# Kernel optimization log

Hardware: AMD Instinct MI355X
Metric: run time of the kernel (lower is better)

Reference implementation:

```python
"""Two layers of a hybrid diffusion / flow-matching backbone over latent tokens.

Each layer: adaLN-modulated pre-RMSNorm, then ONE combined input projection whose
columns are partitioned among three parallel head groups that all read the same
normalised input:
  A) chunked spatial-gating MLP (gMLP style, 4 heads, bidirectional 128x128 mixing per chunk)
  B) multi-scale centred pooling mixer (PoolFormer style, 4 channel groups, windows 2/4/8/16)
  C) multi-head latent attention (DeepSeek-V3 style, low-rank q / kv, decoupled rotary key,
     2-D axial rotary on latent tokens, QK-norm)
The three outputs are concatenated over head groups into ONE output projection, followed
by an adaLN-modulated SwiGLU FFN. Context tokens are an un-noised prefix that shares
all layer weights, is modulated by c_ctx, and reads only context tokens; latent queries
attend in one softmax over all latent keys plus all context keys.

Inputs : x (BATCH, SEQ, D_MODEL), c (BATCH, D_MODEL), ctx (BATCH, CTX_LEN, D_MODEL),
         c_ctx (D_MODEL,), per-layer parameters stacked on a leading DEPTH axis.
Output : latent stream (BATCH, SEQ, D_MODEL).
"""
import jax, jax.numpy as jnp
from jax import lax

D_MODEL = 1024
BATCH = 4
SEQ = 4096
DEPTH = 2

CTX_LEN = 256
GRID_W = 64
CHUNK = 128
Q_BLOCK = 128
W_A = D_MODEL // 4
A_HEADS = 4
A_HEAD_DIM = W_A // A_HEADS
W_B = D_MODEL // 4
POOL_WINDOWS = (2, 4, 8, 16)
B_GROUP = W_B // len(POOL_WINDOWS)
V_DIM = 64
W_C = D_MODEL // 2
MLA_HEADS = W_C // V_DIM
QK_NOPE = 64
QK_ROPE = 32
QK_HEAD = QK_NOPE + QK_ROPE
Q_RANK = 256
KV_RANK = 128
D_MIX = W_A + W_B + W_C
SPLIT_POINTS = (2 * W_A, 2 * W_A + W_B, 2 * W_A + W_B + Q_RANK, 2 * W_A + W_B + Q_RANK + KV_RANK)
D_IN = 2 * W_A + W_B + Q_RANK + KV_RANK + QK_ROPE
D_FF = -(-8 * D_MODEL // (3 * 256)) * 256
ROPE_BASE = 10000.0
EPS = 1e-6
N_MOD = 6


def rms_norm(x, g):
    xf = x.astype(jnp.float32)
    y = xf * lax.rsqrt(jnp.mean(xf * xf, axis=-1, keepdims=True) + EPS)
    return (y * g.astype(jnp.float32)).astype(x.dtype)


def axial_rope_tables(n_tokens):
    """2-D axial rotary angles: first half of rotary pairs by row, second half by column."""
    rows = n_tokens // GRID_W
    row = jnp.repeat(jnp.arange(rows), GRID_W).astype(jnp.float32)
    col = jnp.tile(jnp.arange(GRID_W), rows).astype(jnp.float32)
    n_freq = QK_ROPE // 4
    inv = ROPE_BASE ** (-jnp.arange(n_freq, dtype=jnp.float32) / n_freq)
    ang = jnp.concatenate([row[:, None] * inv, col[:, None] * inv], axis=-1)
    return jnp.cos(ang), jnp.sin(ang)


def apply_rope(x, cos, sin):
    shp = x.shape
    xp = x.astype(jnp.float32).reshape(shp[:-1] + (QK_ROPE // 2, 2))
    x1, x2 = xp[..., 0], xp[..., 1]
    c = cos[None, :, None, :]
    s = sin[None, :, None, :]
    out = jnp.stack([x1 * c - x2 * s, x1 * s + x2 * c], axis=-1)
    return out.reshape(shp).astype(x.dtype)


def chunk_mlp(z, norm_g, w_spatial, b_spatial):
    """gMLP spatial gating within chunks of 128 positions. z: (B, L, 2*W_A) after GELU."""
    bn, n_tok = z.shape[0], z.shape[1]
    u, v = z[..., :W_A], z[..., W_A:]
    v = rms_norm(v, norm_g).reshape(bn, n_tok // CHUNK, CHUNK, A_HEADS, A_HEAD_DIM)
    mixed = jnp.einsum('hij,bnjhd->bnihd', w_spatial, v) + b_spatial.T[:, :, None]
    return u * mixed.reshape(bn, n_tok, W_A)


def multiscale_pool(z, w_pool, pool_scale):
    """Centred mean pooling (cumulative-sum form) minus identity, per-group linear, channel scale."""
    n_tok = z.shape[1]
    zf = z.astype(jnp.float32)
    cs = jnp.concatenate([jnp.zeros_like(zf[:, :1]), jnp.cumsum(zf, axis=1)], axis=1)
    t = jnp.arange(n_tok)
    outs = []
    for g, w in enumerate(POOL_WINDOWS):
        lo = jnp.clip(t - w // 2, 0, n_tok)
        hi = jnp.clip(t + w // 2, 0, n_tok)
        seg = cs[:, :, g * B_GROUP:(g + 1) * B_GROUP]
        mean = (jnp.take(seg, hi, axis=1) - jnp.take(seg, lo, axis=1)) / (hi - lo).astype(jnp.float32)[None, :, None]
        d = (mean - zf[:, :, g * B_GROUP:(g + 1) * B_GROUP]).astype(z.dtype)
        outs.append(jnp.einsum('blc,cd->bld', d, w_pool[g]))
    return jnp.concatenate(outs, axis=-1) * pool_scale


def mla_qkv(p_q, p_kv, p_kr, q_a_norm_g, w_q_b, kv_a_norm_g, w_kv_b, q_norm_g, k_norm_g, rope):
    """Per-head q, k, v of multi-head latent attention from the compressed projections."""
    bn, n_tok = p_q.shape[0], p_q.shape[1]
    q = (rms_norm(p_q, q_a_norm_g) @ w_q_b).reshape(bn, n_tok, MLA_HEADS, QK_HEAD)
    kv = (rms_norm(p_kv, kv_a_norm_g) @ w_kv_b).reshape(bn, n_tok, MLA_HEADS, QK_NOPE + V_DIM)
    k_nope, v = kv[..., :QK_NOPE], kv[..., QK_NOPE:]
    k_rope = jnp.broadcast_to(p_kr[:, :, None, :], (bn, n_tok, MLA_HEADS, QK_ROPE))
    k = jnp.concatenate([k_nope, k_rope], axis=-1)
    q = rms_norm(q, q_norm_g)
    k = rms_norm(k, k_norm_g)
    if rope is not None:
        cos, sin = rope
        q = jnp.concatenate([q[..., :QK_NOPE], apply_rope(q[..., QK_NOPE:], cos, sin)], axis=-1)
        k = jnp.concatenate([k[..., :QK_NOPE], apply_rope(k[..., QK_NOPE:], cos, sin)], axis=-1)
    return q, k, v


def attend_blocks(q, k, v):
    """Bidirectional softmax attention swept over 128-query blocks. q (B,L,H,96), k (B,M,H,96), v (B,M,H,64)."""
    bn, n_tok = q.shape[0], q.shape[1]
    nb = n_tok // Q_BLOCK
    scale = QK_HEAD ** -0.5
    qb = q.reshape(bn, nb, Q_BLOCK, MLA_HEADS, QK_HEAD).transpose(1, 0, 2, 3, 4)

    def one_block(qblk):
        s = jnp.einsum('bqhd,bkhd->bhqk', qblk, k, preferred_element_type=jnp.float32) * scale
        p = jax.nn.softmax(s, axis=-1)
        return jnp.einsum('bhqk,bkhd->bqhd', p.astype(v.dtype), v)

    o = lax.map(one_block, qb)
    return o.transpose(1, 0, 2, 3, 4).reshape(bn, n_tok, MLA_HEADS * V_DIM)


def swiglu(h, w_gate_up, w_down):
    gu = h @ w_gate_up
    return (jax.nn.silu(gu[..., :D_FF]) * gu[..., D_FF:]) @ w_down


def hybrid_layer(x, xc, s_lat, s_ctx, rope, norm1_g, norm2_g, w_ada, b_ada, w_in,
                 sgu_norm_g, w_spatial, b_spatial, w_pool, pool_scale,
                 q_a_norm_g, w_q_b, kv_a_norm_g, w_kv_b, q_norm_g, k_norm_g,
                 w_out, w_gate_up, w_down, update_ctx):
    bn = x.shape[0]
    mod = (s_lat @ w_ada + b_ada).reshape(bn, N_MOD, 1, D_MODEL)
    modc = (s_ctx @ w_ada + b_ada).reshape(N_MOD, 1, 1, D_MODEL)
    sh1, sc1, g1, sh2, sc2, g2 = [mod[:, i] for i in range(N_MOD)]
    sh1c, sc1c, g1c, sh2c, sc2c, g2c = [modc[i] for i in range(N_MOD)]

    h = rms_norm(x, norm1_g) * (1 + sc1) + sh1
    hc = rms_norm(xc, norm1_g) * (1 + sc1c) + sh1c
    a, b, pq, pkv, pkr = jnp.split(h @ w_in, SPLIT_POINTS, axis=-1)
    ac, bc, pqc, pkvc, pkrc = jnp.split(hc @ w_in, SPLIT_POINTS, axis=-1)

    y_a = chunk_mlp(jax.nn.gelu(a, approximate=False), sgu_norm_g, w_spatial, b_spatial)
    y_b = multiscale_pool(b, w_pool, pool_scale)
    q, k, v = mla_qkv(pq, pkv, pkr, q_a_norm_g, w_q_b, kv_a_norm_g, w_kv_b, q_norm_g, k_norm_g, rope)
    qc, kc, vc = mla_qkv(pqc, pkvc, pkrc, q_a_norm_g, w_q_b, kv_a_norm_g, w_kv_b, q_norm_g, k_norm_g, None)
    y_c = attend_blocks(q, jnp.concatenate([kc, k], axis=1), jnp.concatenate([vc, v], axis=1))
    x = x + g1 * (jnp.concatenate([y_a, y_b, y_c], axis=-1) @ w_out)

    h2 = rms_norm(x, norm2_g) * (1 + sc2) + sh2
    x = x + g2 * swiglu(h2, w_gate_up, w_down)

    if update_ctx:
        y_ac = chunk_mlp(jax.nn.gelu(ac, approximate=False), sgu_norm_g, w_spatial, b_spatial)
        y_bc = multiscale_pool(bc, w_pool, pool_scale)
        y_cc = attend_blocks(qc, kc, vc)
        xc = xc + g1c * (jnp.concatenate([y_ac, y_bc, y_cc], axis=-1) @ w_out)
        h2c = rms_norm(xc, norm2_g) * (1 + sc2c) + sh2c
        xc = xc + g2c * swiglu(h2c, w_gate_up, w_down)
    return x, xc


def setup_inputs(seed: int = 0) -> dict:
    key = jax.random.key(seed)
    ks = jax.random.split(key, 28)
    f32 = jnp.float32

    def nrm(k, shape, scale):
        return jax.random.normal(k, shape, f32) * scale

    def gain(k, shape):
        return 1.0 + 0.02 * jax.random.normal(k, shape, f32)

    L = DEPTH
    return {
        "x": nrm(ks[0], (BATCH, SEQ, D_MODEL), 1.0),
        "c": nrm(ks[1], (BATCH, D_MODEL), 1.0),
        "ctx": nrm(ks[2], (BATCH, CTX_LEN, D_MODEL), 1.0),
        "c_ctx": nrm(ks[3], (D_MODEL,), 1.0),
        "norm1_g": gain(ks[4], (L, D_MODEL)),
        "norm2_g": gain(ks[5], (L, D_MODEL)),
        "w_ada": nrm(ks[6], (L, D_MODEL, N_MOD * D_MODEL), 0.5 * D_MODEL ** -0.5),
        "b_ada": nrm(ks[7], (L, N_MOD * D_MODEL), 0.02),
        "w_in": nrm(ks[8], (L, D_MODEL, D_IN), D_MODEL ** -0.5),
        "sgu_norm_g": gain(ks[9], (L, W_A)),
        "w_spatial": nrm(ks[10], (L, A_HEADS, CHUNK, CHUNK), CHUNK ** -0.5),
        "b_spatial": gain(ks[11], (L, A_HEADS, CHUNK)),
        "w_pool": nrm(ks[12], (L, len(POOL_WINDOWS), B_GROUP, B_GROUP), B_GROUP ** -0.5),
        "pool_scale": gain(ks[13], (L, W_B)),
        "q_a_norm_g": gain(ks[14], (L, Q_RANK)),
        "w_q_b": nrm(ks[15], (L, Q_RANK, MLA_HEADS * QK_HEAD), Q_RANK ** -0.5),
        "kv_a_norm_g": gain(ks[16], (L, KV_RANK)),
        "w_kv_b": nrm(ks[17], (L, KV_RANK, MLA_HEADS * (QK_NOPE + V_DIM)), KV_RANK ** -0.5),
        "q_norm_g": gain(ks[18], (L, QK_HEAD)),
        "k_norm_g": gain(ks[19], (L, QK_HEAD)),
        "w_out": nrm(ks[20], (L, D_MIX, D_MODEL), D_MIX ** -0.5),
        "w_gate_up": nrm(ks[21], (L, D_MODEL, 2 * D_FF), D_MODEL ** -0.5),
        "w_down": nrm(ks[22], (L, D_FF, D_MODEL), D_FF ** -0.5),
    }


def reference(x, c, ctx, c_ctx, norm1_g, norm2_g, w_ada, b_ada, w_in, sgu_norm_g,
              w_spatial, b_spatial, w_pool, pool_scale, q_a_norm_g, w_q_b,
              kv_a_norm_g, w_kv_b, q_norm_g, k_norm_g, w_out, w_gate_up, w_down):
    n_tok = x.shape[1]
    rope = axial_rope_tables(n_tok)
    s_lat = jax.nn.silu(c)
    s_ctx = jax.nn.silu(c_ctx)
    xc = ctx
    for i in range(DEPTH):
        x, xc = hybrid_layer(
            x, xc, s_lat, s_ctx, rope, norm1_g[i], norm2_g[i], w_ada[i], b_ada[i], w_in[i],
            sgu_norm_g[i], w_spatial[i], b_spatial[i], w_pool[i], pool_scale[i],
            q_a_norm_g[i], w_q_b[i], kv_a_norm_g[i], w_kv_b[i], q_norm_g[i], k_norm_g[i],
            w_out[i], w_gate_up[i], w_down[i], update_ctx=(i < DEPTH - 1))
    return x
```

## Files before the change

kernel.hip:

```cpp
#include <hip/hip_runtime.h>
#include <cstdint>
#include <cstdio>

constexpr int DM = 1024, NB = 4, SEQ = 4096, CTXL = 256, DEPTH = 2;
constexpr int RL = NB * SEQ;
constexpr int RC = NB * CTXL;
constexpr int R = RL + RC;
constexpr int WA = 256, DIN = 1184, DFF = 2816, NMOD = 6;
constexpr int NH = 8, QKH = 96, QKN = 64, QKR = 32, VD = 64, QRANK = 256, KVRANK = 128;
constexpr int NKEY = CTXL + SEQ;
constexpr float EPS = 1e-6f;
constexpr float QSCALE = 0.10206207261596577f * 1.4426950408889634f;

typedef unsigned short bf16_t;
__device__ __forceinline__ float bf2f(bf16_t v) { return __uint_as_float(((unsigned)v) << 16); }
__device__ __forceinline__ bf16_t f2bf(float f) { unsigned u = __float_as_uint(f); return (bf16_t)((u + 0x7fffu + ((u >> 16) & 1u)) >> 16); }
__device__ __forceinline__ int mrow_of(int r) { return r < RL ? (r >> 12) : 4; }
__device__ __forceinline__ float wave_sum(float v) {
#pragma unroll
    for (int o = 1; o < 64; o <<= 1) v += __shfl_xor(v, o);
    return v;
}
__device__ __forceinline__ float silu_f(float x) { return x / (1.f + __expf(-x)); }
__device__ __forceinline__ float gelu_f(float x) { return 0.5f * x * (1.f + erff(x * 0.70710678118654752f)); }

constexpr size_t MiB = 1u << 20;
constexpr size_t WS_MOD = 1 * MiB;
constexpr size_t WS_BIAS1 = WS_MOD + 256 * 1024;
constexpr size_t WS_BIAS2 = WS_BIAS1 + 64 * 1024;
constexpr size_t WS_ROPE = WS_BIAS2 + 256 * 1024;
constexpr size_t WS_RSQ1 = 2 * MiB;
constexpr size_t WS_RSQ2 = 2 * MiB + 512 * 1024;
constexpr size_t WS_XC = 4 * MiB;
constexpr size_t WS_XG = 8 * MiB;
constexpr size_t WS_MIX = 42 * MiB;
constexpr size_t WS_W = 76 * MiB;
constexpr size_t WS_OV = 120 * MiB;
constexpr size_t WS_ACT = WS_OV;
constexpr size_t WS_U = WS_OV;
constexpr size_t WS_VT = WS_U + (size_t)R * 256 * 2;
constexpr size_t WS_BW = WS_VT + (size_t)R * 256 * 2;
constexpr size_t WS_QA = WS_BW + (size_t)R * 256 * 2;
constexpr size_t WS_KVA = WS_QA + (size_t)R * 256 * 2;
constexpr size_t WS_KR = WS_KVA + (size_t)R * 128 * 2;
constexpr size_t WS_Q = 161 * MiB;
constexpr size_t WS_K = WS_Q + (size_t)R * 768 * 2;
constexpr size_t WS_V = WS_K + (size_t)NB * NH * NKEY * QKH * 2;
constexpr size_t WS_P = 161 * MiB;
static_assert(WS_KR + (size_t)R * 32 * 4 <= WS_Q, "map");
static_assert(WS_V + (size_t)NB * NH * NKEY * VD * 2 <= 256 * MiB, "map");
static_assert(WS_P + (size_t)R * DIN * 4 <= 256 * MiB, "map");
static_assert(WS_ACT + (size_t)R * DFF * 2 <= 256 * MiB, "map");

__device__ __forceinline__ void sincos_d(double x, double& s, double& c) {
    const double k = rint(x * 0.63661977236758134308); const double r = fma(-k, 1.5707963267948966192, x) - k * 6.123233995736766e-17;
    const double r2 = r * r;
    double sp = -7.6471637318198164759e-13; sp = sp * r2 + 1.6059043836821614599e-10; sp = sp * r2 - 2.5052108385441718775e-08; sp = sp * r2 + 2.7557319223985890653e-06; sp = sp * r2 - 1.9841269841269841270e-04; sp = sp * r2 + 8.3333333333333333333e-03; sp = sp * r2 - 1.6666666666666666667e-01; sp = r + r * r2 * sp;
    double cp = 4.7794773323873852974e-14; cp = cp * r2 - 1.1470745597729724714e-11; cp = cp * r2 + 2.0876756987868098979e-09; cp = cp * r2 - 2.7557319223985890653e-07; cp = cp * r2 + 2.4801587301587301587e-05; cp = cp * r2 - 1.3888888888888888889e-03; cp = cp * r2 + 4.1666666666666666667e-02; cp = cp * r2 - 0.5; cp = 1.0 + r2 * cp;
    const int q = ((int)k) & 3;
    s = (q == 0) ? sp : (q == 1) ? cp : (q == 2) ? -sp : -cp;
    c = (q == 0) ? cp : (q == 1) ? -sp : (q == 2) ? -cp : sp;
}
__device__ __forceinline__ float rstd_of(const float* RSQ, int r) { const float4 p = *(const float4*)(RSQ + (size_t)r * 4); return rsqrtf(((p.x + p.y) + (p.z + p.w)) * (1.f / DM) + EPS); }

#define LAS __attribute__((address_space(3)))
#define GAS __attribute__((address_space(1)))
typedef short bf16x8 __attribute__((ext_vector_type(8)));
typedef float f32x4 __attribute__((ext_vector_type(4)));
typedef float f32x2 __attribute__((ext_vector_type(2)));
typedef unsigned u32x4 __attribute__((ext_vector_type(4)));
typedef unsigned u32x2 __attribute__((ext_vector_type(2)));
__device__ __forceinline__ unsigned cvt_pk_bf16(float lo, float hi) { unsigned r; asm volatile("v_cvt_pk_bf16_f32 %0, %1, %2" : "=v"(r) : "v"(lo), "v"(hi)); return r; }
__device__ __forceinline__ float fast_silu(float x) { return x * __builtin_amdgcn_rcpf(1.f + __builtin_amdgcn_exp2f(-1.4426950408889634f * x)); }

constexpr size_t WL_IN = 0;
constexpr size_t WL_OUT = WL_IN + (size_t)1280 * 1024;
constexpr size_t WL_GU = WL_OUT + (size_t)1024 * 1024;
constexpr size_t WL_DN = WL_GU + (size_t)5632 * 1024;
constexpr size_t WL_QB = WL_DN + (size_t)1024 * 2816;
constexpr size_t WL_KVB = WL_QB + (size_t)768 * 256;
constexpr size_t WL_SP = WL_KVB + (size_t)1024 * 128;
constexpr size_t WL_END = WL_SP + (size_t)4 * 128 * 128;
static_assert(WL_END * 2 <= 22 * MiB, "weights per layer");
constexpr size_t WS_WB = WS_W;
constexpr size_t WS_BIAS2P = 3 * MiB;
constexpr size_t WS_BIAS1P = 3 * MiB + 256 * 1024;

namespace pg8 {
constexpr int BM = 256, BK = 64, HALF = 128, HTB = HALF * BK * 2, STAGE_BYTES = 8 * HTB, NXCD = 8, WGM = 4;
__host__ __device__ __forceinline__ int lds_byte(int r, int c) { const int st = (r >> 4) * 2 + (c >> 5), rr = r & 15, cc = c & 31, ob = rr * 64 + cc * 2; return st * 1024 + (ob ^ (((ob >> 9) & 1) << 5)); }
__host__ __device__ __forceinline__ void stage_rc(int b, int& Rr, int& C) { const int st = b / 1024, sb = b % 1024, swz = sb ^ (((sb >> 9) & 1) << 5); Rr = (st >> 1) * 16 + swz / 64; C = (st & 1) * 32 + (swz % 64) / 2; }
__host__ __device__ __forceinline__ int perm32(int rho) { const int n = rho >> 4, i = rho & 15; return 8 * (i >> 2) + 4 * n + (i & 3); }
struct Unit { int pm, pn; };
struct Gemm { const bf16_t* A; const bf16_t* Bt; int M, N, K; };
struct ListOrder {
    int cu0, ncu, nunits, base_pm, npm, base_pn;
    __device__ bool next(int i, Unit& u) const {
        const int j = (int)blockIdx.x - cu0; if (j < 0 || j >= ncu) return false;
        const int idx = i * ncu + j; if (idx >= nunits) return false;
        u.pm = base_pm + idx % npm; u.pn = base_pn + idx / npm; return true;
    }
};
struct StaticOrder {
    int nM, nN, nwg, G, c;
    __device__ void init(int M, int N, int G_, int c_) { nM = M / BM; nN = N / BM; nwg = nM * nN; G = G_; c = c_; }
    __device__ bool next(int i, Unit& u) const {
        if (c < 0) return false; const long L = (long)i * G + c; if (L >= nwg) return false;
        int wgid = (int)L; { const int q = nwg / NXCD, r = nwg % NXCD, xcd = wgid % NXCD, off = wgid / NXCD; wgid = (xcd < r ? xcd * (q + 1) : r * (q + 1) + (xcd - r) * q) + off; }
        const int nig = WGM * nN, gid = wgid / nig, fm = gid * WGM, gsz = (nM - fm) < WGM ? (nM - fm) : WGM;
        u.pm = fm + ((wgid % nig) % gsz); u.pn = (wgid % nig) / gsz; return true;
    }
};
template <class Epi, class Sched>
__device__ __forceinline__ void gemm_phase(LAS unsigned char* lds, LAS unsigned char* xl, const Gemm g, const Sched& S, const Epi& E) {
    int tid = threadIdx.x; asm volatile("" : "+v"(tid));
    const int wid = __builtin_amdgcn_readfirstlane(tid >> 6), lane = tid & 63, wr = wid >> 2, wc = wid & 3, fr = lane & 15, fq = lane >> 4;
    const int K = g.K, nt = K / BK;
    unsigned voffA[2], voffB[2];
#pragma unroll
    for (int i = 0; i < 2; ++i) { int Rr, C; stage_rc(tid * 16 + i * 8192, Rr, C); const int Rb = (Rr & ~31) + perm32(Rr & 31);
        voffA[i] = (unsigned)(Rr * K + C) * 2u; voffB[i] = (unsigned)(Rb * K + C) * 2u; }
    const size_t kstep = (size_t)(BK * 2);
    const size_t hstep = (size_t)HALF * K * 2;
    const size_t tstep = 2 * hstep;
    const unsigned ldsw = (unsigned)wid * 1024u;
    const int aoff = lds_byte(wr * 64 + fr, fq * 8), boff = lds_byte(wc * 32 + fr, fq * 8);
#define PG8_SA(b, h) (((b) * 2 + (h)) * HTB)
#define PG8_SB(b, h) ((4 + (b) * 2 + (h)) * HTB)
#define PG8_STAGE(bufoff, gbase, voff) do { _Pragma("unroll") for (int _i = 0; _i < 2; ++_i) \
        __builtin_amdgcn_global_load_lds((const unsigned*)((const char*)(gbase) + (voff)[_i]), (LAS unsigned*)(lds + (bufoff) + ldsw + _i * 8192), 16, 0, 0); } while (0)
#define PG8_LDA(dst, b, h) do { _Pragma("unroll") for (int m = 0; m < 4; ++m) _Pragma("unroll") for (int k = 0; k < 2; ++k) dst[m][k] = *(const LAS bf16x8*)(lds + PG8_SA(b, h) + aoff + m * 2048 + k * 1024); } while (0)
#define PG8_LDB(dst, b, h) do { _Pragma("unroll") for (int n = 0; n < 2; ++n) _Pragma("unroll") for (int k = 0; k < 2; ++k) dst[n][k] = *(const LAS bf16x8*)(lds + PG8_SB(b, h) + boff + n * 2048 + k * 1024); } while (0)
#define PG8_MMA(ai, bj, At, Bt) do { __builtin_amdgcn_s_setprio(1); _Pragma("unroll") for (int m = 0; m < 4; ++m) _Pragma("unroll") for (int n = 0; n < 2; ++n) _Pragma("unroll") for (int k = 0; k < 2; ++k) \
        acc[ai][bj][m][n] = __builtin_amdgcn_mfma_f32_16x16x32_bf16(Bt[n][k], At[m][k], acc[ai][bj][m][n], 0, 0, 0); __builtin_amdgcn_s_setprio(0); } while (0)
#define PG8_WAIT_V(n) asm volatile("s_waitcnt vmcnt(" #n ")" ::: "memory")
#define PG8_WAIT_L(n) asm volatile("s_waitcnt lgkmcnt(" #n ")" ::: "memory")
#define PG8_BAR __builtin_amdgcn_s_barrier()
#define PG8_SCHED __builtin_amdgcn_sched_barrier(0)
    Unit cur, nxt; int ui = 0;
    if (!S.next(0, cur)) return;
    E.prefetch(cur, tid, xl + 8192 + 256 + wid * 256);
    f32x4 acc[2][2][4][2];
#pragma unroll
    for (int a = 0; a < 2; ++a)
#pragma unroll
        for (int b = 0; b < 2; ++b)
#pragma unroll
            for (int m = 0; m < 4; ++m)
#pragma unroll
                for (int n = 0; n < 2; ++n) acc[a][b][m][n] = (f32x4){0.f, 0.f, 0.f, 0.f};
    bf16x8 At[4][2], B0[2][2], B1[2][2];
    const char* cA = (const char*)g.A + (size_t)cur.pm * tstep; const char* cB = (const char*)g.Bt + (size_t)cur.pn * tstep;
    PG8_STAGE(PG8_SB(0, 0), cB, voffB); PG8_STAGE(PG8_SB(0, 1), cB + hstep, voffB); PG8_STAGE(PG8_SA(0, 0), cA, voffA); PG8_STAGE(PG8_SA(0, 1), cA + hstep, voffA);
    if (wr == 1) PG8_BAR;
    PG8_WAIT_V(2); PG8_BAR;
    PG8_STAGE(PG8_SB(1, 0), cB + kstep, voffB); PG8_STAGE(PG8_SA(1, 0), cA + kstep, voffA); PG8_STAGE(PG8_SB(1, 1), cB + hstep + kstep, voffB);
    PG8_WAIT_V(6); PG8_BAR;
    for (;;) {
        const bool has_next = S.next(ui + 1, nxt);
        const char* nA = has_next ? (const char*)g.A + (size_t)nxt.pm * tstep : cA; const char* nB = has_next ? (const char*)g.Bt + (size_t)nxt.pn * tstep : cB;
        for (int t = 0; t < nt; t += 2) {
            const bool last = (t == nt - 2);
            const char* a1 = cA + (size_t)(t + 1) * kstep;
            const char* a2 = last ? nA : cA + (size_t)(t + 2) * kstep; const char* b2 = last ? nB : cB + (size_t)(t + 2) * kstep;
            const char* a3 = a2 + kstep; const char* b3 = b2 + kstep;
            PG8_LDB(B0, 0, 0); PG8_LDB(B1, 0, 1); PG8_SCHED; PG8_LDA(At, 0, 0); PG8_STAGE(PG8_SA(1, 1), a1 + hstep, voffA);
            PG8_WAIT_V(8); PG8_WAIT_L(0); PG8_BAR; PG8_MMA(0, 0, At, B0); PG8_MMA(0, 1, At, B1); PG8_BAR; PG8_SCHED;
            PG8_LDA(At, 0, 1); PG8_STAGE(PG8_SB(0, 0), b2, voffB); PG8_STAGE(PG8_SB(0, 1), b2 + hstep, voffB); PG8_STAGE(PG8_SA(0, 0), a2, voffA);
            PG8_WAIT_V(8); PG8_WAIT_L(0); PG8_BAR; PG8_MMA(1, 0, At, B0); PG8_MMA(1, 1, At, B1); PG8_BAR; PG8_SCHED;
            PG8_LDB(B0, 1, 0); PG8_LDB(B1, 1, 1); PG8_SCHED; PG8_LDA(At, 1, 0); PG8_STAGE(PG8_SA(0, 1), a2 + hstep, voffA);
            PG8_WAIT_V(8); PG8_WAIT_L(0); PG8_BAR; PG8_MMA(0, 0, At, B0); PG8_MMA(0, 1, At, B1); PG8_BAR; PG8_SCHED;
            PG8_LDA(At, 1, 1); PG8_STAGE(PG8_SB(1, 0), b3, voffB); PG8_STAGE(PG8_SB(1, 1), b3 + hstep, voffB); PG8_STAGE(PG8_SA(1, 0), a3, voffA);
            PG8_WAIT_V(8); PG8_WAIT_L(0); PG8_BAR; PG8_MMA(1, 0, At, B0); PG8_MMA(1, 1, At, B1); PG8_BAR; PG8_SCHED;
        }
        if (wr == 0) PG8_BAR;
        { int fr_ = fr, fq_ = fq; asm volatile("" : "+v"(fr_), "+v"(fq_)); E(acc, cur, wr, wc, fr_, fq_, xl); }
        if (!has_next) break;
#pragma unroll
        for (int a = 0; a < 2; ++a)
#pragma unroll
            for (int b = 0; b < 2; ++b)
#pragma unroll
                for (int m = 0; m < 4; ++m)
#pragma unroll
                    for (int n = 0; n < 2; ++n) acc[a][b][m][n] = (f32x4){0.f, 0.f, 0.f, 0.f};
        cur = nxt; cA = nA; cB = nB; ++ui;
        if (wr == 1) PG8_BAR;
    }
    PG8_WAIT_V(0);
    PG8_BAR;
#undef PG8_SA
#undef PG8_SB
#undef PG8_STAGE
#undef PG8_LDA
#undef PG8_LDB
#undef PG8_MMA
}
}

__device__ __forceinline__ f32x4 ld4(const float* p) { return *(const f32x4*)p; }
struct EpiGU {
    bf16_t* ACT; const float* RSQ; const float* BIAS;
    __device__ __forceinline__ void prefetch(const pg8::Unit&, int, LAS unsigned char*) const {}
    __device__ __forceinline__ void operator()(f32x4 (&acc)[2][2][4][2], const pg8::Unit& u, int wr, int wc, int fr, int fq, LAS unsigned char*) const {
        const int row0 = u.pm * 256 + wr * 64 + fr; const int mr = mrow_of(u.pm * 256);
        const float* bb = BIAS + (size_t)mr * (2 * DFF) + u.pn * 256 + wc * 32 + 8 * fq;
        const f32x4 bg0 = ld4(bb), bg1 = ld4(bb + 4), bu0 = ld4(bb + 128), bu1 = ld4(bb + 132);
        bf16_t* ob = ACT + u.pn * 128 + wc * 32 + 8 * fq;
        float rsv[8];
        { f32x4 pq_[8];
#pragma unroll
          for (int q = 0; q < 8; ++q) pq_[q] = ld4(RSQ + (size_t)(row0 + (q >> 2) * 128 + (q & 3) * 16) * 4);
          __builtin_amdgcn_sched_barrier(0);
#pragma unroll
          for (int q = 0; q < 8; ++q) rsv[q] = rsqrtf(((pq_[q][0] + pq_[q][1]) + (pq_[q][2] + pq_[q][3])) * (1.f / DM) + EPS); }
#pragma unroll
        for (int ai = 0; ai < 2; ++ai)
#pragma unroll
            for (int m = 0; m < 4; ++m) { const int row = row0 + ai * 128 + m * 16; const float rs = rsv[ai * 4 + m];
                const f32x4 g0 = acc[ai][0][m][0] * rs + bg0, g1 = acc[ai][0][m][1] * rs + bg1, u0 = acc[ai][1][m][0] * rs + bu0, u1 = acc[ai][1][m][1] * rs + bu1;
                u32x4 w; w.x = cvt_pk_bf16(fast_silu(g0[0]) * u0[0], fast_silu(g0[1]) * u0[1]); w.y = cvt_pk_bf16(fast_silu(g0[2]) * u0[2], fast_silu(g0[3]) * u0[3]);
                w.z = cvt_pk_bf16(fast_silu(g1[0]) * u1[0], fast_silu(g1[1]) * u1[1]); w.w = cvt_pk_bf16(fast_silu(g1[2]) * u1[2], fast_silu(g1[3]) * u1[3]);
                *(u32x4*)(ob + (size_t)row * DFF) = w; }
    }
};
struct EpiRes {
    float* XL; float* XC; const float* XLr; const float* XCr; const float* gate; float* RSQ; bf16_t* XG; const float* ng; const float* nsc; int do_next; int pad;
    __device__ __forceinline__ void prefetch(const pg8::Unit& u, int tid, LAS unsigned char* dump) const {
        const float* xrbase = u.pm < 64 ? XLr + (size_t)(u.pm * 256) * DM : XCr + (size_t)(u.pm * 256 - RL) * DM;
#pragma unroll
        for (int j = 0; j < 4; ++j) { const int id = j * 512 + tid; __builtin_amdgcn_global_load_lds((const unsigned*)(xrbase + (size_t)(id >> 3) * DM + u.pn * 256 + (id & 7) * 32), (LAS unsigned*)dump, 4, 0, 0); }
    }
    __device__ __forceinline__ void operator()(f32x4 (&acc)[2][2][4][2], const pg8::Unit& u, int wr, int wc, int fr, int fq, LAS unsigned char* xl) const {
        const int mr = mrow_of(u.pm * 256); const int col0 = u.pn * 256 + wc * 32 + 8 * fq; const int rl0 = wr * 64 + fr;
        float* xbase = u.pm < 64 ? XL + (size_t)(u.pm * 256) * DM : XC + (size_t)(u.pm * 256 - RL) * DM;
        const float* xrbase = u.pm < 64 ? XLr + (size_t)(u.pm * 256) * DM : XCr + (size_t)(u.pm * 256 - RL) * DM;
        LAS float* P = (LAS float*)xl;
        float ss[8];
#pragma unroll
        for (int q = 0; q < 8; ++q) ss[q] = 0.f;
#pragma unroll
        for (int bj = 0; bj < 2; ++bj) {
            f32x4 gt[2], gm[2];
#pragma unroll
            for (int n = 0; n < 2; ++n) { const int c = col0 + bj * 128 + 4 * n; gt[n] = ld4(gate + (size_t)mr * (NMOD * DM) + c);
                if (do_next) gm[n] = ld4(ng + c) * (ld4(nsc + (size_t)mr * (NMOD * DM) + c) + 1.f); else gm[n] = (f32x4){0.f, 0.f, 0.f, 0.f}; }
#pragma unroll
            for (int ai = 0; ai < 2; ++ai) {
                f32x4 xv[4][2];
#pragma unroll
                for (int m = 0; m < 4; ++m) { const unsigned off = (unsigned)((rl0 + ai * 128 + m * 16) * DM + col0 + bj * 128) * 4u;
                    const float* xp = (const float*)((const char*)xrbase + off); xv[m][0] = ld4(xp); xv[m][1] = ld4(xp + 4); }
#pragma unroll
                for (int m = 0; m < 4; ++m) { const int q = ai * 4 + m; const int rl = rl0 + ai * 128 + m * 16; const unsigned off = (unsigned)(rl * DM + col0 + bj * 128) * 4u; float* xp = (float*)((char*)xbase + off);
                    const f32x4 y0 = xv[m][0] + gt[0] * acc[ai][bj][m][0], y1 = xv[m][1] + gt[1] * acc[ai][bj][m][1];
                    *(f32x4*)(xp) = y0; *(f32x4*)(xp + 4) = y1;
                    if (do_next) { ss[q] += (y0[0] * y0[0] + y0[1] * y0[1]) + (y0[2] * y0[2] + y0[3] * y0[3]) + (y1[0] * y1[0] + y1[1] * y1[1]) + (y1[2] * y1[2] + y1[3] * y1[3]);
                        const f32x4 z0 = y0 * gm[0], z1 = y1 * gm[1]; u32x4 w; w.x = cvt_pk_bf16(z0[0], z0[1]); w.y = cvt_pk_bf16(z0[2], z0[3]); w.z = cvt_pk_bf16(z1[0], z1[1]); w.w = cvt_pk_bf16(z1[2], z1[3]);
                        *(u32x4*)((char*)(XG + (size_t)(u.pm * 256) * DM) + (off >> 1)) = w; } }
                asm volatile("" ::: "memory");
            }
        }
        if (do_next) {
#pragma unroll
            for (int q = 0; q < 8; ++q) { float t = ss[q]; t += __shfl_xor(t, 16); t += __shfl_xor(t, 32); if (fq == 0) P[(rl0 + (q >> 2) * 128 + (q & 3) * 16) * 4 + wc] = t; }
        }
        if (do_next) {
            asm volatile("s_waitcnt lgkmcnt(0)" ::: "memory"); __builtin_amdgcn_s_barrier(); asm volatile("" ::: "memory");
            const int tid = threadIdx.x;
            if (tid < 256) { const f32x4 p = *(const LAS f32x4*)(P + tid * 4); RSQ[(size_t)(u.pm * 256 + tid) * 4 + u.pn] = (p[0] + p[1]) + (p[2] + p[3]); }
        }
    }
};


__device__ __forceinline__ float gelu_fast(float v) {
    const float av = fabsf(v), d = av * 0.2316418882f + 1.0f, t = __builtin_amdgcn_rcpf(d);
    float q = t * 0.5307027145f + (-0.7265760135f); q = q * t + 0.7107068705f; q = q * t + (-0.142248368f); q = q * t + 0.127414796f; q = q * t;
    const float e = __builtin_amdgcn_exp2f((v * v) * (-0.72134752044f));
    const float m = v * (q * e), r = v - m; return v < 0.f ? m : r;
}
struct EpiG1 {
    const float* RSQ; const float* BIAS; const float* sgu_g; const float* qa_g; const float* kva_g;
    bf16_t* U; bf16_t* VT; bf16_t* BW; bf16_t* QA; bf16_t* KVA; float* KR;
    __device__ __forceinline__ void prefetch(const pg8::Unit&, int, LAS unsigned char*) const {}
#define G1_PACK(v0, v1) (u32x4){cvt_pk_bf16((v0)[0], (v0)[1]), cvt_pk_bf16((v0)[2], (v0)[3]), cvt_pk_bf16((v1)[0], (v1)[1]), cvt_pk_bf16((v1)[2], (v1)[3])}
#define G1_SS(v) (((v)[0] * (v)[0] + (v)[1] * (v)[1]) + ((v)[2] * (v)[2] + (v)[3] * (v)[3]))
    __device__ __forceinline__ void operator()(f32x4 (&acc)[2][2][4][2], const pg8::Unit& u, int wr, int wc, int fr, int fq, LAS unsigned char* xl) const {
        const int mr = mrow_of(u.pm * 256); const int cl = wc * 32 + 8 * fq; const int rl0 = wr * 64 + fr; const int pn = u.pn;
        LAS float* P = (LAS float*)xl;
        {   f32x4 bv[2][2];
#pragma unroll
            for (int bj = 0; bj < 2; ++bj)
#pragma unroll
                for (int n = 0; n < 2; ++n) bv[bj][n] = ld4(BIAS + (size_t)mr * 1280 + pn * 256 + bj * 128 + cl + 4 * n);
            const bool act = (pn <= 1);
            float rsv[8];
            { f32x4 pq_[8];
#pragma unroll
              for (int q = 0; q < 8; ++q) pq_[q] = ld4(RSQ + (size_t)(u.pm * 256 + rl0 + (q >> 2) * 128 + (q & 3) * 16) * 4);
              __builtin_amdgcn_sched_barrier(0);
#pragma unroll
              for (int q = 0; q < 8; ++q) rsv[q] = rsqrtf(((pq_[q][0] + pq_[q][1]) + (pq_[q][2] + pq_[q][3])) * (1.f / DM) + EPS); }
#pragma unroll
            for (int ai = 0; ai < 2; ++ai)
#pragma unroll
                for (int m = 0; m < 4; ++m) { const float rs = rsv[ai * 4 + m];
#pragma unroll
                    for (int bj = 0; bj < 2; ++bj)
#pragma unroll
                        for (int n = 0; n < 2; ++n) { f32x4 v = acc[ai][bj][m][n] * rs + bv[bj][n];
                            if (act) v = (f32x4){gelu_fast(v[0]), gelu_fast(v[1]), gelu_fast(v[2]), gelu_fast(v[3])};
                            acc[ai][bj][m][n] = v; }
                    if (m & 1) asm volatile("" ::: "memory"); }
        }
        if (pn == 0) {
#pragma unroll
            for (int ai = 0; ai < 2; ++ai)
#pragma unroll
                for (int m = 0; m < 4; ++m) { const int row = u.pm * 256 + rl0 + ai * 128 + m * 16;
#pragma unroll
                    for (int bj = 0; bj < 2; ++bj) *(u32x4*)(U + (size_t)row * 256 + bj * 128 + cl) = G1_PACK(acc[ai][bj][m][0], acc[ai][bj][m][1]); }
            return;
        }
        if (pn == 2) {
#pragma unroll
            for (int ai = 0; ai < 2; ++ai)
#pragma unroll
                for (int m = 0; m < 4; ++m) { const int row = u.pm * 256 + rl0 + ai * 128 + m * 16;
#pragma unroll
                    for (int bj = 0; bj < 2; ++bj) *(u32x4*)(BW + (size_t)row * 256 + bj * 128 + cl) = G1_PACK(acc[ai][bj][m][0], acc[ai][bj][m][1]); }
            return;
        }
#pragma unroll
        for (int ai = 0; ai < 2; ++ai)
#pragma unroll
            for (int m = 0; m < 4; ++m) { float ss = G1_SS(acc[ai][0][m][0]) + G1_SS(acc[ai][0][m][1]);
                if (pn != 4) ss += G1_SS(acc[ai][1][m][0]) + G1_SS(acc[ai][1][m][1]);
                ss += __shfl_xor(ss, 16); ss += __shfl_xor(ss, 32);
                if (fq == 0) P[(rl0 + ai * 128 + m * 16) * 4 + wc] = ss; }
        asm volatile("s_waitcnt lgkmcnt(0)" ::: "memory"); __builtin_amdgcn_s_barrier(); asm volatile("" ::: "memory");
        if (pn == 1) {
#pragma unroll
            for (int bj = 0; bj < 2; ++bj) { const f32x4 g0 = ld4(sgu_g + bj * 128 + cl), g1 = ld4(sgu_g + bj * 128 + cl + 4);
#pragma unroll
                for (int ai = 0; ai < 2; ++ai)
#pragma unroll
                    for (int m = 0; m < 4; ++m) { const int rl = rl0 + ai * 128 + m * 16; const int row = u.pm * 256 + rl;
                        const f32x4 p = *(const LAS f32x4*)(P + rl * 4); const float rn = rsqrtf(((p[0] + p[1]) + (p[2] + p[3])) * (1.f / 256.f) + EPS);
                        const f32x4 v0 = acc[ai][bj][m][0] * rn * g0, v1 = acc[ai][bj][m][1] * rn * g1;
                        const int jrow = row & 127; bf16_t* vt = VT + ((((size_t)(row >> 7) * 8 + ((bj * 128 + cl) >> 5)) * 8 + (jrow >> 4)) * 64 + ((jrow >> 3) & 1) * 32 + ((bj * 128 + cl) & 31)) * 8 + (jrow & 7);
#pragma unroll
                        for (int i = 0; i < 4; ++i) { vt[(size_t)i * 8] = (bf16_t)(cvt_pk_bf16(v0[i], 0.f) & 0xffffu); vt[(size_t)(4 + i) * 8] = (bf16_t)(cvt_pk_bf16(v1[i], 0.f) & 0xffffu); } } }
        } else if (pn == 3) {
#pragma unroll
            for (int bj = 0; bj < 2; ++bj) { const f32x4 g0 = ld4(qa_g + bj * 128 + cl), g1 = ld4(qa_g + bj * 128 + cl + 4);
#pragma unroll
                for (int ai = 0; ai < 2; ++ai)
#pragma unroll
                    for (int m = 0; m < 4; ++m) { const int rl = rl0 + ai * 128 + m * 16; const int row = u.pm * 256 + rl;
                        const f32x4 p = *(const LAS f32x4*)(P + rl * 4); const float rn = rsqrtf(((p[0] + p[1]) + (p[2] + p[3])) * (1.f / 256.f) + EPS);
                        const f32x4 v0 = acc[ai][bj][m][0] * rn * g0, v1 = acc[ai][bj][m][1] * rn * g1;
                        { const int c8 = bj * 16 + wc * 4 + fq; *(u32x4*)(QA + ((((size_t)(row >> 5) * 16 + (c8 >> 1)) * 64 + (c8 & 1) * 32 + (row & 31)) * 8)) = G1_PACK(v0, v1); } } }
        } else {
            const f32x4 g0 = ld4(kva_g + cl), g1 = ld4(kva_g + cl + 4);
#pragma unroll
            for (int ai = 0; ai < 2; ++ai)
#pragma unroll
                for (int m = 0; m < 4; ++m) { const int rl = rl0 + ai * 128 + m * 16; const int row = u.pm * 256 + rl;
                    const f32x4 p = *(const LAS f32x4*)(P + rl * 4); const float rn = rsqrtf(((p[0] + p[1]) + (p[2] + p[3])) * (1.f / 128.f) + EPS);
                    const f32x4 v0 = acc[ai][0][m][0] * rn * g0, v1 = acc[ai][0][m][1] * rn * g1;
                    { const int c8 = wc * 4 + fq; *(u32x4*)(KVA + ((((size_t)(row >> 5) * 8 + (c8 >> 1)) * 64 + (c8 & 1) * 32 + (row & 31)) * 8)) = G1_PACK(v0, v1); }
                    if (wc == 0) { *(f32x4*)(KR + (size_t)row * 32 + 8 * fq) = acc[ai][1][m][0]; *(f32x4*)(KR + (size_t)row * 32 + 8 * fq + 4) = acc[ai][1][m][1]; } }
        }
    }
#undef G1_PACK
#undef G1_SS
};


namespace att {
using s16x4 = __attribute__((ext_vector_type(4))) short;
using f32x16 = __attribute__((ext_vector_type(16))) float;
constexpr int KROW = 208;
constexpr int NBUF = 3, SHM_V = 64 * 64 * 2, SHM_K = 64 * KROW, OFF_K = NBUF * SHM_V, OFF_WS = OFF_K + NBUF * SHM_K, SHM_ATTN = OFF_WS + 8 * 64 * 4;
#define ASBAR() __builtin_amdgcn_sched_barrier(0)
__device__ __forceinline__ int crow(int r, int hi) { return (r & 3) + 8 * (r >> 2) + 4 * hi; }
__device__ __forceinline__ int v_st(int k, int c) { const int kk = (k & ~0xC) | ((k & 4) << 1) | ((k & 8) >> 1); return ((kk >> 3) * 2 + (c >> 5)) * 512 + ((kk & 7) * 32 + (c & 31)) * 2; }
__device__ __forceinline__ int v_rd_base(int lane) { return ((lane & 3) << 3) | (((lane >> 2) & 3) << 6) | (((lane >> 4) & 1) << 5) | (((lane >> 5) & 1) << 8); }
constexpr int v_rd_off(int d0, int ks, int half) { return d0 * 512 + ks * 2048 + half * 1024; }
template <int OFF> __device__ __forceinline__ s16x4 tr_read(int vb) { s16x4 r; asm volatile("ds_read_b64_tr_b16 %0, %1 offset:%2" : "=&v"(r) : "v"(vb), "i"(OFF) : "memory"); return r; }
__device__ __forceinline__ void partialSM(f32x16& p0, f32x16& p1) {
#pragma unroll
    for (int r = 0; r < 16; ++r) p0[r] = __builtin_amdgcn_exp2f(p0[r]);
}
__device__ __forceinline__ void finishSM(f32x16& p0, f32x16& p1, float& l_reg, bf16x8& pa0, bf16x8& pa1, bf16x8& pa2, bf16x8& pa3) {
#pragma unroll
    for (int r = 0; r < 16; ++r) p1[r] = __builtin_amdgcn_exp2f(p1[r]);
    f32x2 s2a = {p0[0], p0[1]}, s2b = {p1[0], p1[1]};
#pragma unroll
    for (int r = 2; r < 16; r += 2) { s2a += (f32x2){p0[r], p0[r + 1]}; s2b += (f32x2){p1[r], p1[r + 1]}; }
    s2a += s2b; l_reg += s2a[0] + s2a[1];
#define PK4(P, BASE, OUT) do { unsigned a0 = cvt_pk_bf16(P[BASE + 0], P[BASE + 1]), a1 = cvt_pk_bf16(P[BASE + 2], P[BASE + 3]);   \
    unsigned b0 = cvt_pk_bf16(P[BASE + 4], P[BASE + 5]), b1 = cvt_pk_bf16(P[BASE + 6], P[BASE + 7]);                              \
    auto r0 = __builtin_amdgcn_permlane32_swap(a0, b0, false, false); auto r1 = __builtin_amdgcn_permlane32_swap(a1, b1, false, false); \
    u32x4 w = {r0[0], r1[0], r0[1], r1[1]}; OUT = *reinterpret_cast<bf16x8*>(&w); } while (0)
    PK4(p0, 0, pa0); PK4(p0, 8, pa1); PK4(p1, 0, pa2); PK4(p1, 8, pa3);
#undef PK4
}
__device__ __forceinline__ void qkt(f32x16& p0, f32x16& p1, LAS const unsigned char* Ks, const bf16x8 (&qr)[6], int r32, int hi) {
    p0 = f32x16{}; p1 = f32x16{};
#pragma unroll
    for (int d0 = 0; d0 < 6; ++d0) {
        const bf16x8 b0 = *(LAS const bf16x8*)(Ks + r32 * KROW + d0 * 32 + hi * 16);
        const bf16x8 b1 = *(LAS const bf16x8*)(Ks + (32 + r32) * KROW + d0 * 32 + hi * 16);
        p0 = __builtin_amdgcn_mfma_f32_32x32x16_bf16(b0, qr[d0], p0, 0, 0, 0);
        p1 = __builtin_amdgcn_mfma_f32_32x32x16_bf16(b1, qr[d0], p1, 0, 0, 0); }
}
template <int D0> __device__ __forceinline__ void pv_one(f32x16& od, int vb, bf16x8 pa0, bf16x8 pa1, bf16x8 pa2, bf16x8 pa3) {
    const s16x4 l0 = tr_read<v_rd_off(D0, 0, 0)>(vb), h0 = tr_read<v_rd_off(D0, 0, 1)>(vb), l1 = tr_read<v_rd_off(D0, 1, 0)>(vb), h1 = tr_read<v_rd_off(D0, 1, 1)>(vb);
    const s16x4 l2 = tr_read<v_rd_off(D0, 2, 0)>(vb), h2 = tr_read<v_rd_off(D0, 2, 1)>(vb), l3 = tr_read<v_rd_off(D0, 3, 0)>(vb), h3 = tr_read<v_rd_off(D0, 3, 1)>(vb);
    asm volatile("s_waitcnt lgkmcnt(0)" ::: "memory"); ASBAR();
#define PK(L, H) (bf16x8){L[0], L[1], L[2], L[3], H[0], H[1], H[2], H[3]}
    od = __builtin_amdgcn_mfma_f32_32x32x16_bf16(pa0, PK(l0, h0), od, 0, 0, 0);
    od = __builtin_amdgcn_mfma_f32_32x32x16_bf16(pa1, PK(l1, h1), od, 0, 0, 0);
    od = __builtin_amdgcn_mfma_f32_32x32x16_bf16(pa2, PK(l2, h2), od, 0, 0, 0);
    od = __builtin_amdgcn_mfma_f32_32x32x16_bf16(pa3, PK(l3, h3), od, 0, 0, 0);
#undef PK
}
template <int BASE> __device__ __forceinline__ bf16x8 pack8(const f32x16& P) {
    unsigned a0 = cvt_pk_bf16(P[BASE + 0], P[BASE + 1]), a1 = cvt_pk_bf16(P[BASE + 2], P[BASE + 3]), b0 = cvt_pk_bf16(P[BASE + 4], P[BASE + 5]), b1 = cvt_pk_bf16(P[BASE + 6], P[BASE + 7]);
    auto r0 = __builtin_amdgcn_permlane32_swap(a0, b0, false, false); auto r1 = __builtin_amdgcn_permlane32_swap(a1, b1, false, false);
    u32x4 w = {r0[0], r1[0], r0[1], r1[1]}; return *reinterpret_cast<bf16x8*>(&w);
}
__device__ __forceinline__ void arope(const float* __restrict__ ROPE, int t, int pp, float& x1, float& x2) {
    const int pos = pp < 8 ? (t >> 6) : (t & 63); const f32x2 cs = *(const f32x2*)(ROPE + (pos * 8 + (pp & 7)) * 2);
    const float y1 = x1 * cs[0] - x2 * cs[1], y2 = x1 * cs[1] + x2 * cs[0]; x1 = y1; x2 = y2;
}
__device__ __forceinline__ void attn_unit(const bf16_t* __restrict__ QA, const bf16_t* __restrict__ WQh, const float* __restrict__ qn_g, const float* __restrict__ ROPE, int row0, const bf16_t* __restrict__ Kh, const bf16_t* __restrict__ Vh, bf16_t* __restrict__ Ob, int seq, LAS unsigned char* lds) {
    int tid = threadIdx.x; asm volatile("" : "+v"(tid));
    const int wid = __builtin_amdgcn_readfirstlane(tid >> 6), lane = tid & 63, r32 = lane & 31, hi = lane >> 5;
    LAS float* wsf = (LAS float*)(lds + OFF_WS) + wid * 64; LAS float* li_l = wsf;
    float l_reg = 0; f32x16 o[2] = {}; bf16x8 qr[6];
    const bool isK = wid < 4; const int t = tid & 255;
    const unsigned char* gbase = isK ? (const unsigned char*)Kh : (const unsigned char*)Vh; const int tstride = isK ? 64 * 96 * 2 : 64 * 64 * 2;
    int loff0, loff1, loff2;
    { const int c0 = t, c1 = t + 256, c2 = t + 512;
      loff0 = isK ? (c0 / 12) * KROW + (c0 % 12) * 16 : v_st(c0 >> 3, (c0 & 7) * 8);
      loff1 = isK ? (c1 / 12) * KROW + (c1 % 12) * 16 : v_st(c1 >> 3, (c1 & 7) * 8);
      loff2 = (c2 / 12) * KROW + (c2 % 12) * 16; }
    const int vb0 = (int)(uintptr_t)(lds) + v_rd_base(lane);
    bf16x8 sA0, sA1, sA2, sB0, sB1, sB2;
#define SLOAD(S, tile) do { const unsigned char* p_ = gbase + (size_t)(tile) * tstride + t * 16; S##0 = *(const bf16x8*)(p_); S##1 = *(const bf16x8*)(p_ + 4096); if (isK) S##2 = *(const bf16x8*)(p_ + 8192); } while (0)
#define SWRITE(b, S) do { LAS unsigned char* d_ = lds + (isK ? OFF_K + (b) * SHM_K : (b) * SHM_V); *(LAS bf16x8*)(d_ + loff0) = S##0; *(LAS bf16x8*)(d_ + loff1) = S##1; if (isK) *(LAS bf16x8*)(d_ + loff2) = S##2; } while (0)
    f32x16 pA0, pA1, pB0, pB1; bf16x8 pa0, pa1, pa2, pa3; const int NT = seq / 64;
    int b_prev = 0, b_cur = 1, b_next = 2;
#define ROT3() do { b_prev = b_cur; b_cur = b_next; b_next = (b_next == NBUF - 1) ? 0 : b_next + 1; } while (0)
#define STEP(PC0, PC1, PP0, PP1, SW, SL, i) do { \
        ASBAR(); qkt(PC0, PC1, lds + OFF_K + b_cur * SHM_K, qr, r32, hi); \
        finishSM(PP0, PP1, l_reg, pa0, pa1, pa2, pa3); ASBAR(); \
        if ((i) + 1 < NT) SWRITE(b_next, SW); \
        if ((i) + 2 < NT) SLOAD(SL, (i) + 2); ASBAR(); \
        pv_one<0>(o[0], vb0 + b_prev * SHM_V, pa0, pa1, pa2, pa3); pv_one<1>(o[1], vb0 + b_prev * SHM_V, pa0, pa1, pa2, pa3); partialSM(PC0, PC1); \
        __syncthreads(); ROT3(); } while (0)
    SLOAD(sA, 0);
    {
        f32x16 qa_[3];
#pragma unroll
        for (int b = 0; b < 3; ++b) qa_[b] = f32x16{};
        const bf16_t* ap = QA + ((size_t)((row0 >> 5) + wid) * 16 * 64 + lane) * 8; const bf16_t* wp = WQh + (size_t)lane * 8;
        bf16x8 fr[2][2][4];
#define AQLOAD(S, g) do { _Pragma("unroll") for (int kk = 0; kk < 2; ++kk) { const int ks = 2 * (g) + kk; fr[S][kk][0] = *(const bf16x8*)(ap + (size_t)ks * 512); \
            _Pragma("unroll") for (int b = 0; b < 3; ++b) fr[S][kk][1 + b] = *(const bf16x8*)(wp + (size_t)(b * 16 + ks) * 512); } } while (0)
        AQLOAD(0, 0);
#pragma unroll
        for (int g = 0; g < 8; ++g) {
            if (g + 1 < 8) { if (g & 1) AQLOAD(0, g + 1); else AQLOAD(1, g + 1); }
            __builtin_amdgcn_sched_barrier(0);
#pragma unroll
            for (int kk = 0; kk < 2; ++kk)
#pragma unroll
                for (int b = 0; b < 3; ++b) qa_[b] = __builtin_amdgcn_mfma_f32_32x32x16_bf16(fr[g & 1][kk][1 + b], fr[g & 1][kk][0], qa_[b], 0, 0, 0);
            __builtin_amdgcn_sched_barrier(0);
        }
#undef AQLOAD
        const int row = row0 + wid * 32 + r32; const bool lat = row < RL; const int tq = row & 4095;
        float ss = 0.f;
#pragma unroll
        for (int b = 0; b < 3; ++b)
#pragma unroll
            for (int r = 0; r < 16; ++r) ss += qa_[b][r] * qa_[b][r];
        { auto rr = __builtin_amdgcn_permlane32_swap(__float_as_uint(ss), __float_as_uint(ss), false, false); ss = __uint_as_float(rr[0]) + __uint_as_float(rr[1]); }
        const float rn = rsqrtf(ss * (1.f / 96.f) + EPS) * QSCALE;
#pragma unroll
        for (int b = 0; b < 3; ++b)
#pragma unroll
            for (int rq = 0; rq < 4; ++rq) { const f32x4 g = ld4(qn_g + 32 * b + 8 * rq + 4 * hi);
                float v0 = qa_[b][4 * rq] * rn * g[0], v1 = qa_[b][4 * rq + 1] * rn * g[1], v2 = qa_[b][4 * rq + 2] * rn * g[2], v3 = qa_[b][4 * rq + 3] * rn * g[3];
                if (b == 2 && lat) { const int pp = 4 * rq + 2 * hi; arope(ROPE, tq, pp, v0, v1); arope(ROPE, tq, pp + 1, v2, v3); }
                qa_[b][4 * rq] = v0; qa_[b][4 * rq + 1] = v1; qa_[b][4 * rq + 2] = v2; qa_[b][4 * rq + 3] = v3; }
        qr[0] = pack8<0>(qa_[0]); qr[1] = pack8<8>(qa_[0]); qr[2] = pack8<0>(qa_[1]); qr[3] = pack8<8>(qa_[1]); qr[4] = pack8<0>(qa_[2]); qr[5] = pack8<8>(qa_[2]);
    }
    SWRITE(0, sA); SLOAD(sB, 1); if (2 < NT) SLOAD(sA, 2); __syncthreads();
    qkt(pA0, pA1, lds + OFF_K, qr, r32, hi); partialSM(pA0, pA1);
    SWRITE(1, sB); __syncthreads();
    for (int i = 1; i + 1 < NT; i += 2) {
        STEP(pB0, pB1, pA0, pA1, sA, sB, i);
        STEP(pA0, pA1, pB0, pB1, sB, sA, i + 1);
    }
    ASBAR(); qkt(pB0, pB1, lds + OFF_K + b_cur * SHM_K, qr, r32, hi);
    finishSM(pA0, pA1, l_reg, pa0, pa1, pa2, pa3); ASBAR();
    pv_one<0>(o[0], vb0 + b_prev * SHM_V, pa0, pa1, pa2, pa3); pv_one<1>(o[1], vb0 + b_prev * SHM_V, pa0, pa1, pa2, pa3); partialSM(pB0, pB1);
    finishSM(pB0, pB1, l_reg, pa0, pa1, pa2, pa3); ASBAR();
    pv_one<0>(o[0], vb0 + b_cur * SHM_V, pa0, pa1, pa2, pa3); pv_one<1>(o[1], vb0 + b_cur * SHM_V, pa0, pa1, pa2, pa3);
    { auto rr = __builtin_amdgcn_permlane32_swap(__float_as_uint(l_reg), __float_as_uint(l_reg), false, false); l_reg = __uint_as_float(rr[0]) + __uint_as_float(rr[1]); }
#undef STEP
#undef ROT3
    if (hi == 0) li_l[r32] = l_reg; asm volatile("s_waitcnt lgkmcnt(0)" ::: "memory");
    int hi_e = hi, r32_e = r32; asm volatile("" : "+v"(hi_e), "+v"(r32_e));
    bf16_t* Ow = Ob + (size_t)(wid * 32 + 4 * hi_e) * DM + r32_e;
#pragma unroll
    for (int r = 0; r < 16; ++r) { const int orow = (r & 3) + 8 * (r >> 2); const float rl = __builtin_amdgcn_rcpf(li_l[orow + 4 * hi_e]);
#pragma unroll
        for (int d0 = 0; d0 < 2; ++d0) Ow[(size_t)orow * DM + d0 * 32] = (bf16_t)(cvt_pk_bf16(o[d0][r] * rl, 0.f) & 0xffffu); }
    __syncthreads();
#undef SLOAD
#undef SWRITE
}
#undef ASBAR
}


namespace g2 {
using f32x16 = __attribute__((ext_vector_type(16))) float;
__device__ __forceinline__ int crow(int r, int hi) { return (r & 3) + 8 * (r >> 2) + 4 * hi; }
__device__ __forceinline__ float half_swap_sum(float v) { auto rr = __builtin_amdgcn_permlane32_swap(__float_as_uint(v), __float_as_uint(v), false, false); return __uint_as_float(rr[0]) + __uint_as_float(rr[1]); }
__device__ __forceinline__ void rope_pair(const float* __restrict__ ROPE, int t, int pp, float& x1, float& x2) {
    const int pos = pp < 8 ? (t >> 6) : (t & 63); const f32x2 cs = *(const f32x2*)(ROPE + (pos * 8 + (pp & 7)) * 2);
    const float y1 = x1 * cs[0] - x2 * cs[1], y2 = x1 * cs[1] + x2 * cs[0]; x1 = y1; x2 = y2;
}
template <int NTG>
__device__ __forceinline__ void q_item(const bf16_t* __restrict__ QA, const bf16_t* __restrict__ WQ, const float* __restrict__ qn_g, const float* __restrict__ ROPE, bf16_t* __restrict__ Q, int row0, int h, int lane) {
    const int r32 = lane & 31, hi = lane >> 5;
    f32x16 acc[NTG][3];
#pragma unroll
    for (int tg = 0; tg < NTG; ++tg)
#pragma unroll
        for (int b = 0; b < 3; ++b) acc[tg][b] = f32x16{};
    const bf16_t* wp = WQ + ((size_t)(h * 3) * 16 * 64 + lane) * 8; const bf16_t* ap = QA + ((size_t)(row0 >> 5) * 16 * 64 + lane) * 8;
    bf16x8 fr[2][2][5];
#define G2_QLOAD(S, g) do { _Pragma("unroll") for (int kk = 0; kk < 2; ++kk) { const int ks = 2 * (g) + kk; _Pragma("unroll") for (int tg = 0; tg < NTG; ++tg) fr[S][kk][tg] = *(const bf16x8*)(ap + (size_t)(16 * tg + ks) * 512); \
        _Pragma("unroll") for (int b = 0; b < 3; ++b) fr[S][kk][2 + b] = *(const bf16x8*)(wp + (size_t)(b * 16 + ks) * 512); } } while (0)
    G2_QLOAD(0, 0);
#pragma unroll
    for (int g = 0; g < 8; ++g) {
        if (g + 1 < 8) { if (g & 1) G2_QLOAD(0, g + 1); else G2_QLOAD(1, g + 1); }
        __builtin_amdgcn_sched_barrier(0);
#pragma unroll
        for (int kk = 0; kk < 2; ++kk)
#pragma unroll
            for (int b = 0; b < 3; ++b)
#pragma unroll
                for (int tg = 0; tg < NTG; ++tg) acc[tg][b] = __builtin_amdgcn_mfma_f32_32x32x16_bf16(fr[g & 1][kk][2 + b], fr[g & 1][kk][tg], acc[tg][b], 0, 0, 0);
        __builtin_amdgcn_sched_barrier(0);
    }
#undef G2_QLOAD
#pragma unroll
    for (int tg = 0; tg < NTG; ++tg) { const int row = row0 + tg * 32 + r32; const bool lat = row < RL; const int t = row & 4095;
        float ss = 0.f;
#pragma unroll
        for (int b = 0; b < 3; ++b)
#pragma unroll
            for (int r = 0; r < 16; ++r) ss += acc[tg][b][r] * acc[tg][b][r];
        ss = half_swap_sum(ss); const float rn = rsqrtf(ss * (1.f / 96.f) + EPS) * QSCALE;
        bf16_t* qo = Q + ((size_t)row * NH + h) * QKH + 4 * hi;
#pragma unroll
        for (int b = 0; b < 3; ++b)
#pragma unroll
            for (int rq = 0; rq < 4; ++rq) { const int f0 = 32 * b + 8 * rq + 4 * hi; const f32x4 g = ld4(qn_g + f0);
                float v0 = acc[tg][b][4 * rq] * rn * g[0], v1 = acc[tg][b][4 * rq + 1] * rn * g[1], v2 = acc[tg][b][4 * rq + 2] * rn * g[2], v3 = acc[tg][b][4 * rq + 3] * rn * g[3];
                if (b == 2 && lat) { const int pp = 4 * rq + 2 * hi; rope_pair(ROPE, t, pp, v0, v1); rope_pair(ROPE, t, pp + 1, v2, v3); }
                *(u32x2*)(qo + 32 * b + 8 * rq) = (u32x2){cvt_pk_bf16(v0, v1), cvt_pk_bf16(v2, v3)}; } }
}
__device__ __forceinline__ void kv_item(const bf16_t* __restrict__ KVA, const float* __restrict__ KR, const bf16_t* __restrict__ WKV, const float* __restrict__ kn_g, const float* __restrict__ ROPE,
                                        bf16_t* __restrict__ Kb, bf16_t* __restrict__ Vb, int row0, int h, int lane) {
    const int r32 = lane & 31, hi = lane >> 5;
    f32x16 acc[4];
#pragma unroll
    for (int b = 0; b < 4; ++b) acc[b] = f32x16{};
    const bf16_t* wp = WKV + ((size_t)(h * 4) * 8 * 64 + lane) * 8; const bf16_t* ap = KVA + ((size_t)(row0 >> 5) * 8 * 64 + lane) * 8;
    bf16x8 fr[2][2][5];
#define G2_KLOAD(S, g) do { _Pragma("unroll") for (int kk = 0; kk < 2; ++kk) { const int ks = 2 * (g) + kk; fr[S][kk][0] = *(const bf16x8*)(ap + (size_t)ks * 512); \
        _Pragma("unroll") for (int b = 0; b < 4; ++b) fr[S][kk][1 + b] = *(const bf16x8*)(wp + (size_t)(b * 8 + ks) * 512); } } while (0)
    G2_KLOAD(0, 0);
#pragma unroll
    for (int g = 0; g < 4; ++g) {
        if (g + 1 < 4) { if (g & 1) G2_KLOAD(0, g + 1); else G2_KLOAD(1, g + 1); }
        __builtin_amdgcn_sched_barrier(0);
#pragma unroll
        for (int kk = 0; kk < 2; ++kk)
#pragma unroll
            for (int b = 0; b < 4; ++b) acc[b] = __builtin_amdgcn_mfma_f32_32x32x16_bf16(fr[g & 1][kk][1 + b], fr[g & 1][kk][0], acc[b], 0, 0, 0);
        __builtin_amdgcn_sched_barrier(0);
    }
#undef G2_KLOAD
    const int row = row0 + r32; const bool lat = row < RL; const int bb = lat ? (row >> 12) : ((row - RL) >> 8), t = lat ? (row & 4095) : ((row - RL) & 255), key = lat ? CTXL + t : t;
    float kr[16];
    { const float* krp = KR + (size_t)row * 32 + 16 * hi;
#pragma unroll
      for (int q = 0; q < 4; ++q) { const f32x4 v = ld4(krp + 4 * q); kr[4 * q] = v[0]; kr[4 * q + 1] = v[1]; kr[4 * q + 2] = v[2]; kr[4 * q + 3] = v[3]; } }
    float ss = 0.f;
#pragma unroll
    for (int b = 0; b < 2; ++b)
#pragma unroll
        for (int r = 0; r < 16; ++r) ss += acc[b][r] * acc[b][r];
#pragma unroll
    for (int i = 0; i < 16; ++i) ss += kr[i] * kr[i];
    ss = half_swap_sum(ss); const float rn = rsqrtf(ss * (1.f / 96.f) + EPS);
    bf16_t* ko = Kb + (((size_t)bb * NH + h) * NKEY + key) * QKH; bf16_t* vo = Vb + (((size_t)bb * NH + h) * NKEY + key) * VD;
#pragma unroll
    for (int b = 0; b < 2; ++b)
#pragma unroll
        for (int rq = 0; rq < 4; ++rq) { const int f0 = 32 * b + 8 * rq + 4 * hi; const f32x4 g = ld4(kn_g + f0);
            *(u32x2*)(ko + f0) = (u32x2){cvt_pk_bf16(acc[b][4 * rq] * rn * g[0], acc[b][4 * rq + 1] * rn * g[1]), cvt_pk_bf16(acc[b][4 * rq + 2] * rn * g[2], acc[b][4 * rq + 3] * rn * g[3])};
            *(u32x2*)(vo + f0) = (u32x2){cvt_pk_bf16(acc[2 + b][4 * rq], acc[2 + b][4 * rq + 1]), cvt_pk_bf16(acc[2 + b][4 * rq + 2], acc[2 + b][4 * rq + 3])}; }
    unsigned pk[8];
#pragma unroll
    for (int q = 0; q < 8; ++q) { float x1 = kr[2 * q] * rn * kn_g[64 + 16 * hi + 2 * q], x2 = kr[2 * q + 1] * rn * kn_g[65 + 16 * hi + 2 * q];
        if (lat) rope_pair(ROPE, t, 8 * hi + q, x1, x2);
        pk[q] = cvt_pk_bf16(x1, x2); }
    *(u32x4*)(ko + 64 + 16 * hi) = (u32x4){pk[0], pk[1], pk[2], pk[3]}; *(u32x4*)(ko + 72 + 16 * hi) = (u32x4){pk[4], pk[5], pk[6], pk[7]};
}
__device__ __forceinline__ void sp_item(const bf16_t* __restrict__ VT, const bf16_t* __restrict__ WSP, const float* __restrict__ bsp, const bf16_t* __restrict__ U, bf16_t* __restrict__ MIX, int chunk, int h, int ih, int lane) {
    const int r32 = lane & 31, hi = lane >> 5;
    f32x16 acc[2][2];
#pragma unroll
    for (int cb = 0; cb < 2; ++cb)
#pragma unroll
        for (int ib = 0; ib < 2; ++ib) acc[cb][ib] = f32x16{};
    const bf16_t* vp = VT + (((size_t)chunk * 8 + 2 * h) * 8 * 64 + lane) * 8;     const bf16_t* wp = WSP + ((size_t)(h * 4 + 2 * ih) * 8 * 64 + lane) * 8;
    bf16x8 fr[2][2][4];
#define G2_SLOAD(S, g) do { _Pragma("unroll") for (int kk = 0; kk < 2; ++kk) { const int ks = 2 * (g) + kk; fr[S][kk][0] = *(const bf16x8*)(vp + (size_t)ks * 512); fr[S][kk][1] = *(const bf16x8*)(vp + (size_t)(8 + ks) * 512); \
        fr[S][kk][2] = *(const bf16x8*)(wp + (size_t)ks * 512); fr[S][kk][3] = *(const bf16x8*)(wp + (size_t)(8 + ks) * 512); } } while (0)
    G2_SLOAD(0, 0);
#pragma unroll
    for (int g = 0; g < 4; ++g) {
        if (g + 1 < 4) { if (g & 1) G2_SLOAD(0, g + 1); else G2_SLOAD(1, g + 1); }
        __builtin_amdgcn_sched_barrier(0);
#pragma unroll
        for (int kk = 0; kk < 2; ++kk) {
            acc[0][0] = __builtin_amdgcn_mfma_f32_32x32x16_bf16(fr[g & 1][kk][0], fr[g & 1][kk][2], acc[0][0], 0, 0, 0); acc[0][1] = __builtin_amdgcn_mfma_f32_32x32x16_bf16(fr[g & 1][kk][0], fr[g & 1][kk][3], acc[0][1], 0, 0, 0);
            acc[1][0] = __builtin_amdgcn_mfma_f32_32x32x16_bf16(fr[g & 1][kk][1], fr[g & 1][kk][2], acc[1][0], 0, 0, 0); acc[1][1] = __builtin_amdgcn_mfma_f32_32x32x16_bf16(fr[g & 1][kk][1], fr[g & 1][kk][3], acc[1][1], 0, 0, 0); }
        __builtin_amdgcn_sched_barrier(0);
    }
#undef G2_SLOAD
#pragma unroll
    for (int ib = 0; ib < 2; ++ib) { const int i = 64 * ih + 32 * ib + r32; const float bias = bsp[h * 128 + i]; const size_t row = (size_t)chunk * 128 + i;
#pragma unroll
        for (int cb = 0; cb < 2; ++cb)
#pragma unroll
            for (int rq = 0; rq < 4; ++rq) { const int c = 64 * h + 32 * cb + 8 * rq + 4 * hi; const u32x2 uu = *(const u32x2*)(U + row * 256 + c);
                const float u0 = __uint_as_float(uu[0] << 16), u1 = __uint_as_float(uu[0] & 0xffff0000u), u2 = __uint_as_float(uu[1] << 16), u3 = __uint_as_float(uu[1] & 0xffff0000u);
                *(u32x2*)(MIX + row * DM + c) = (u32x2){cvt_pk_bf16(u0 * (acc[cb][ib][4 * rq] + bias), u1 * (acc[cb][ib][4 * rq + 1] + bias)), cvt_pk_bf16(u2 * (acc[cb][ib][4 * rq + 2] + bias), u3 * (acc[cb][ib][4 * rq + 3] + bias))}; } }
}
__device__ __forceinline__ void pool_block(const bf16_t* __restrict__ BW, const float* __restrict__ pscale, bf16_t* __restrict__ MIX, int row0, LAS unsigned char* lds, int tid) {
    int t0, ntok; if (row0 < RL) { t0 = row0 & 4095; ntok = SEQ; } else { t0 = (row0 - RL) & 255; ntok = CTXL; }
    const int base = row0 - t0;
    __syncthreads();
#pragma unroll
    for (int j = 0; j < 5; ++j) { const int idx = tid + 512 * j; const int rr = idx >> 5, ch = idx & 31; const int t = t0 - 8 + rr;
        u32x4 v = (u32x4){0u, 0u, 0u, 0u}; if (t >= 0 && t < ntok) v = *(const u32x4*)(BW + (size_t)(base + t) * 256 + ch * 8);
        *(LAS u32x4*)(lds + rr * 512 + ch * 16) = v; }
    __syncthreads();
#pragma unroll
    for (int j = 0; j < 4; ++j) { const int idx = tid + 512 * j; const int rr = idx >> 5, ch = idx & 31, n0 = ch * 8, g = n0 >> 6, hw = 1 << g; const int t = t0 + rr;
        const int lo = max(t - hw, 0), hi = min(t + hw, ntok);
        float sm[8];
#pragma unroll
        for (int q = 0; q < 8; ++q) sm[q] = 0.f;
#pragma unroll
        for (int d = -8; d < 8; ++d) { if (d >= -hw && d < hw) { const u32x4 v = *(const LAS u32x4*)(lds + (rr + 8 + d) * 512 + ch * 16);
#pragma unroll
                for (int q = 0; q < 4; ++q) { sm[2 * q] += __uint_as_float(v[q] << 16); sm[2 * q + 1] += __uint_as_float(v[q] & 0xffff0000u); } } }
        const float inv = 1.f / (float)(hi - lo); const u32x4 v = *(const LAS u32x4*)(lds + (rr + 8) * 512 + ch * 16); const f32x4 p0 = ld4(pscale + n0), p1 = ld4(pscale + n0 + 4);
        float z[8];
#pragma unroll
        for (int q = 0; q < 4; ++q) { z[2 * q] = sm[2 * q] * inv - __uint_as_float(v[q] << 16); z[2 * q + 1] = sm[2 * q + 1] * inv - __uint_as_float(v[q] & 0xffff0000u); }
        *(u32x4*)(MIX + (size_t)(row0 + rr) * DM + 256 + n0) = (u32x4){cvt_pk_bf16(z[0] * p0[0], z[1] * p0[1]), cvt_pk_bf16(z[2] * p0[2], z[3] * p0[3]), cvt_pk_bf16(z[4] * p1[0], z[5] * p1[1]), cvt_pk_bf16(z[6] * p1[2], z[7] * p1[3])}; }
}
}

__device__ __forceinline__ void transpose_item(const float* W, int ldw, int K, bf16_t* WT, int k0, int n0, int dst_row0, LAS float* scr, int lane) {
    float tv[32];
#pragma unroll
    for (int i = 0; i < 32; ++i) tv[i] = W[(size_t)(k0 + 2 * i + (lane >> 5)) * ldw + n0 + (lane & 31)];
#pragma unroll
    for (int i = 0; i < 32; ++i) scr[(2 * i + (lane >> 5)) * 33 + (lane & 31)] = tv[i];
    asm volatile("s_waitcnt lgkmcnt(0)" ::: "memory");
    const int c = lane & 7;
#pragma unroll
    for (int j = 0; j < 4; ++j) { const int n = (lane >> 3) + 8 * j; const LAS float* sp = scr + (8 * c) * 33 + n;
        u32x4 o; o.x = cvt_pk_bf16(sp[0 * 33], sp[1 * 33]); o.y = cvt_pk_bf16(sp[2 * 33], sp[3 * 33]); o.z = cvt_pk_bf16(sp[4 * 33], sp[5 * 33]); o.w = cvt_pk_bf16(sp[6 * 33], sp[7 * 33]);
        *(u32x4*)(WT + (size_t)(dst_row0 + n) * K + k0 + 8 * c) = o; }
    asm volatile("s_waitcnt lgkmcnt(0)" ::: "memory");
}


__device__ __forceinline__ void fold_item(const float* w_in_l, const float* w_pool_l, bf16_t* WT, int k0, int g, int dh, LAS float* scr, int lane) {
    {   f32x4 av[8], wv[8];
#pragma unroll
        for (int i = 0; i < 8; ++i) av[i] = ld4(w_in_l + (size_t)(k0 + i * 4 + (lane >> 4)) * DIN + 512 + 64 * g + (lane & 15) * 4);
#pragma unroll
        for (int i = 0; i < 8; ++i) wv[i] = ld4(w_pool_l + (size_t)g * 64 * 64 + (size_t)(i * 8 + (lane >> 3)) * 64 + 32 * dh + (lane & 7) * 4);
#pragma unroll
        for (int i = 0; i < 8; ++i) { *(LAS f32x4*)(scr + (i * 4 + (lane >> 4)) * 64 + (lane & 15) * 4) = av[i]; *(LAS f32x4*)(scr + 2048 + (i * 8 + (lane >> 3)) * 32 + (lane & 7) * 4) = wv[i]; }
    }
    asm volatile("s_waitcnt lgkmcnt(0)" ::: "memory");
    const int ch = lane >> 5, d = lane & 31;
    float acc[32];
#pragma unroll
    for (int j = 0; j < 32; ++j) acc[j] = 0.f;
#pragma unroll 2
    for (int cc = 0; cc < 32; ++cc) { const float wvv = scr[2048 + (ch * 32 + cc) * 32 + d];
#pragma unroll
        for (int j = 0; j < 32; ++j) acc[j] += scr[j * 64 + ch * 32 + cc] * wvv; }
    asm volatile("s_waitcnt lgkmcnt(0)" ::: "memory");
#pragma unroll
    for (int j = 0; j < 32; ++j) { auto rr = __builtin_amdgcn_permlane32_swap(__float_as_uint(acc[j]), __float_as_uint(acc[j]), false, false); acc[j] = __uint_as_float(rr[0]) + __uint_as_float(rr[1]); }
    if (ch == 0) {
#pragma unroll
        for (int j = 0; j < 32; ++j) scr[j * 33 + d] = acc[j]; }
    asm volatile("s_waitcnt lgkmcnt(0)" ::: "memory");
    const int c = lane & 3;
#pragma unroll
    for (int jj = 0; jj < 2; ++jj) { const int n = (lane >> 2) + 16 * jj; const LAS float* sp = scr + (8 * c) * 33 + n;
        u32x4 o; o.x = cvt_pk_bf16(sp[0 * 33], sp[1 * 33]); o.y = cvt_pk_bf16(sp[2 * 33], sp[3 * 33]); o.z = cvt_pk_bf16(sp[4 * 33], sp[5 * 33]); o.w = cvt_pk_bf16(sp[6 * 33], sp[7 * 33]);
        *(u32x4*)(WT + (size_t)(512 + 64 * g + 32 * dh + n) * DM + k0 + 8 * c) = o; }
    asm volatile("s_waitcnt lgkmcnt(0)" ::: "memory");
}

template <bool GU>
__device__ __forceinline__ void transpose_block(const float* __restrict__ W, int ldw, int Kdim, bf16_t* __restrict__ WT, int k0, int n0, int width, LAS float* tile, int tid) {
    const int wave = tid >> 6, lane = tid & 63;
    __syncthreads();
    { const int col4 = lane * 4; f32x4 v[8];
      if (col4 < width) {
#pragma unroll
        for (int i = 0; i < 8; ++i) v[i] = ld4(W + (size_t)(k0 + 8 * i + wave) * ldw + n0 + col4);
#pragma unroll
        for (int i = 0; i < 8; ++i) { LAS float* t_ = tile + (8 * i + wave) * 257 + col4; t_[0] = v[i][0]; t_[1] = v[i][1]; t_[2] = v[i][2]; t_[3] = v[i][3]; } } }
    __syncthreads();
    const int c = lane & 7;
#pragma unroll
    for (int jj = 0; jj < 4; ++jj) { const int nl = 32 * wave + (lane >> 3) + 8 * jj;
        if (nl < width) { const LAS float* sp = tile + (8 * c) * 257 + nl;
            u32x4 o; o.x = cvt_pk_bf16(sp[0 * 257], sp[1 * 257]); o.y = cvt_pk_bf16(sp[2 * 257], sp[3 * 257]); o.z = cvt_pk_bf16(sp[4 * 257], sp[5 * 257]); o.w = cvt_pk_bf16(sp[6 * 257], sp[7 * 257]);
            const int n = n0 + nl; int dst = n; if (GU) { const int f = n % DFF, isup = n / DFF; dst = 256 * (f / 128) + 128 * isup + (f % 128); }
            *(u32x4*)(WT + (size_t)dst * Kdim + k0 + 8 * c) = o; } }
}

#define XB_TMO      128
#define XB_XCNT(j)  (256  + 64 * (j))
#define XB_XSUB(j)  (1280 + 64 * (j))
#define XB_XGEN(j)  (2304 + 64 * (j))
#define XB_TOP      3328
#define XB_TOPGEN   3392
#define XCD_BAR_WORDS 3456
#define XB_SPIN_CAP (1u << 18)
__device__ __forceinline__ unsigned xb_ld(unsigned* p)              { return __hip_atomic_load(p, __ATOMIC_RELAXED, __HIP_MEMORY_SCOPE_AGENT); }
__device__ __forceinline__ unsigned xb_add(unsigned* p, unsigned v) { return __hip_atomic_fetch_add(p, v, __ATOMIC_RELAXED, __HIP_MEMORY_SCOPE_AGENT); }
__device__ __forceinline__ unsigned xb_xcc_id() { return (unsigned)__builtin_amdgcn_s_getreg((3 << 11) | 20) & 0xFu; }
#define XB_SPIN(cond, bar) do { unsigned _sp = 0; while (cond) { __builtin_amdgcn_s_sleep(1); \
    if ((++_sp & 255u) == 0u) { if (xb_ld(&(bar)[XB_TMO])) break; if (_sp > XB_SPIN_CAP) { atomicAdd(&(bar)[XB_TMO], 1u); break; } } } } while (0)
struct XcdBarrier { unsigned* bar; unsigned x; volatile LAS unsigned* st; };
__device__ __forceinline__ XcdBarrier xcd_barrier_post(unsigned* bar, volatile LAS unsigned* st) {
    XcdBarrier b; b.bar = bar; b.x = xb_xcc_id(); b.st = st;
    if (threadIdx.x == 0) (void)xb_add(&bar[XB_XCNT(b.x)], 1u);
    return b;
}
__device__ __forceinline__ void xcd_barrier_complete(unsigned* bar, unsigned x, unsigned& nloc, unsigned& nx) {
    const unsigned G = gridDim.x * gridDim.y * gridDim.z;
    unsigned sum, cnt, mine, sp = 0u;
    for (;;) {
        sum = 0u; cnt = 0u; mine = 0u;
#pragma unroll
        for (unsigned j = 0; j < 16; ++j) { const unsigned c = xb_ld(&bar[XB_XCNT(j)]); sum += c; cnt += (c > 0u) ? 1u : 0u; mine = (j == x) ? c : mine; }
        if (sum == G) break;
        __builtin_amdgcn_s_sleep(1);
        if ((++sp & 255u) == 0u) { if (xb_ld(&bar[XB_TMO])) break; if (sp > XB_SPIN_CAP) { atomicAdd(&bar[XB_TMO], 1u); break; } }
    }
    nloc = mine > 0u ? mine : 1u; nx = cnt > 0u ? cnt : 1u;
}
__device__ __forceinline__ void xcd_barrier(const XcdBarrier& b) {
    asm volatile("s_waitcnt vmcnt(0)" ::: "memory");
    __syncthreads();
    if (threadIdx.x == 0) {
        unsigned* bar = b.bar;
        __builtin_amdgcn_s_waitcnt(0);
        unsigned nloc = b.st[0], nx = b.st[1];
        if (nloc == 0u) { xcd_barrier_complete(bar, b.x, nloc, nx); b.st[0] = nloc; b.st[1] = nx; }
        const unsigned old = xb_add(&bar[XB_XSUB(b.x)], 1u);
        const unsigned gen = old / nloc;
        if (old + 1u == (gen + 1u) * nloc) {
            __builtin_amdgcn_fence(__ATOMIC_RELEASE, "agent");
            asm volatile("s_waitcnt vmcnt(0)" ::: "memory");
            const unsigned og = xb_add(&bar[XB_TOP], 1u);
            const unsigned tg = og / nx;
            if (og + 1u == (tg + 1u) * nx) xb_add(&bar[XB_TOPGEN], 1u);
            else XB_SPIN(xb_ld(&bar[XB_TOPGEN]) == tg, bar);
            __builtin_amdgcn_fence(__ATOMIC_ACQUIRE, "agent");
            xb_add(&bar[XB_XGEN(b.x)], 1u);
            asm volatile("s_waitcnt vmcnt(0)" ::: "memory");
        } else {
            XB_SPIN(xb_ld(&bar[XB_XGEN(b.x)]) == gen, bar);
            __builtin_amdgcn_fence(__ATOMIC_ACQUIRE, "agent");
            asm volatile("s_waitcnt vmcnt(0)" ::: "memory");
        }
    }
    __syncthreads();
}

struct MkArgs { const float* in[23]; float* out; unsigned char* ws; int ph_lo, ph_hi; int dry, pad; };
constexpr int MK_LDS = 147456;
constexpr int MK_XL_OFF = 131072;
enum { PH_P0A = 0, PH_P0B = 1, PH_L0 = 2, PH_PER_LAYER = 6, PH_G1 = 0, PH_G2 = 1, PH_G3 = 2, PH_G4 = 3, PH_G5 = 4, PH_G6 = 5, PH_END = 14 };

typedef const __attribute__((address_space(4))) MkArgs* KargPtr;
#define KARG() ({ KargPtr p_ = (KargPtr)__builtin_amdgcn_kernarg_segment_ptr(); asm volatile("" : "+s"(p_)); p_; })
#define WSP(kp, off) ((kp)->ws + (off))
#define BLK() ({ int b_ = (int)blockIdx.x; asm volatile("" : "+s"(b_)); b_; })

__device__ __forceinline__ void weight_prep(KargPtr kp, unsigned char* ws, int l, int bi, int nb, LAS unsigned char* lds, int tid, int parts) {
    const int lane = tid & 63, wave = __builtin_amdgcn_readfirstlane(tid >> 6);
    bf16_t* WB = (bf16_t*)(ws + WS_WB + (size_t)l * 22 * MiB);
    {   LAS float* tile = (LAS float*)lds;
        constexpr int B_IN = 16 * 4, B_OUT = 16 * 4, B_GU = 16 * 22, B_DN = 44 * 4, B_L = B_IN + B_OUT + B_GU + B_DN;
        for (int it = bi; it < B_L; it += nb) { int r = it; const int part = (r >= B_GU + B_DN && r < B_GU + B_DN + B_IN) ? 1 : 2; if (!(parts & part)) continue;
            if (r < B_GU) { transpose_block<true>(kp->in[21] + (size_t)l * DM * 2 * DFF, 2 * DFF, DM, WB + WL_GU, (r / 22) * 64, (r % 22) * 256, 256, tile, tid); continue; } r -= B_GU;
            if (r < B_DN) { transpose_block<false>(kp->in[22] + (size_t)l * DFF * DM, DM, DFF, WB + WL_DN, (r / 4) * 64, (r % 4) * 256, 256, tile, tid); continue; } r -= B_DN;
            if (r < B_IN) { const int nq = r % 4, n0 = (nq < 2 ? nq : nq + 1) * 256; transpose_block<false>(kp->in[8] + (size_t)l * DM * DIN, DIN, DM, WB + WL_IN, (r / 4) * 64, n0, n0 == 1024 ? 160 : 256, tile, tid); continue; } r -= B_IN;
            transpose_block<false>(kp->in[20] + (size_t)l * DM * DM, DM, DM, WB + WL_OUT, (r / 4) * 64, (r % 4) * 256, 256, tile, tid);
        }
        __syncthreads();
    }
    LAS float* scr = (LAS float*)(lds + wave * 16384);
    constexpr int I_FOLD = 32 * 8, I_Z = 96 * DM / 512, I_SP = 4 * 4 * 8, I_QF = 8 * 3 * 16, I_KF = 8 * 4 * 8, I_ALL = I_FOLD + I_Z + I_SP + I_QF + I_KF;
    if (parts & 1)
    for (int it = bi * 8 + wave; it < I_ALL; it += nb * 8) { int r = it;
        if (r < I_FOLD) { const int kb = r >> 3, g = (r >> 1) & 3, dh = r & 1; fold_item(kp->in[8] + (size_t)l * DM * DIN, kp->in[12] + (size_t)l * 4 * 64 * 64, WB + WL_IN, kb * 32, g, dh, scr, lane); continue; } r -= I_FOLD;
        if (r < I_SP) {
            const int h = r >> 5, ib = (r >> 3) & 3, ks = r & 7; const float* sp_ = kp->in[10] + (size_t)l * 4 * 128 * 128 + ((size_t)h * 128 + 32 * ib + (lane & 31)) * 128 + 16 * ks + 8 * (lane >> 5); const f32x4 x0 = ld4(sp_), x1 = ld4(sp_ + 4);
            *(u32x4*)(WB + WL_SP + ((size_t)r * 64 + lane) * 8) = (u32x4){cvt_pk_bf16(x0[0], x0[1]), cvt_pk_bf16(x0[2], x0[3]), cvt_pk_bf16(x1[0], x1[1]), cvt_pk_bf16(x1[2], x1[3])}; continue; } r -= I_SP;
        if (r < I_QF) {
            const int h = r / 48, b = (r / 16) % 3, ks = r & 15; const float* src = kp->in[15] + (size_t)l * 256 * 768 + (size_t)(16 * ks + 8 * (lane >> 5)) * 768 + 96 * h + 32 * b + (lane & 31); float e_[8];
#pragma unroll
            for (int e = 0; e < 8; ++e) e_[e] = src[(size_t)e * 768];
            *(u32x4*)(WB + WL_QB + ((size_t)r * 64 + lane) * 8) = (u32x4){cvt_pk_bf16(e_[0], e_[1]), cvt_pk_bf16(e_[2], e_[3]), cvt_pk_bf16(e_[4], e_[5]), cvt_pk_bf16(e_[6], e_[7])}; continue; } r -= I_QF;
        if (r < I_KF) {
            const int h = r >> 5, b = (r >> 3) & 3, ks = r & 7; const float* src = kp->in[17] + (size_t)l * 128 * 1024 + (size_t)(16 * ks + 8 * (lane >> 5)) * 1024 + 128 * h + 32 * b + (lane & 31); float e_[8];
#pragma unroll
            for (int e = 0; e < 8; ++e) e_[e] = src[(size_t)e * 1024];
            *(u32x4*)(WB + WL_KVB + ((size_t)r * 64 + lane) * 8) = (u32x4){cvt_pk_bf16(e_[0], e_[1]), cvt_pk_bf16(e_[2], e_[3]), cvt_pk_bf16(e_[4], e_[5]), cvt_pk_bf16(e_[6], e_[7])}; continue; } r -= I_KF;
        { unsigned z_ = 0u; asm volatile("" : "+v"(z_)); *(u32x4*)(WB + WL_IN + (size_t)DIN * DM + (size_t)r * 512 + lane * 8) = (u32x4){z_, z_, z_, z_}; }
    }
}
__device__ __forceinline__ void bias_items(unsigned char* ws, int l, int bi, int nb, int tid, int which) {
    const int lane = tid & 63, wave = __builtin_amdgcn_readfirstlane(tid >> 6);
    const float* MOD = (const float*)(ws + WS_MOD); float* BIAS1P = (float*)(ws + WS_BIAS1P); float* BIAS2P = (float*)(ws + WS_BIAS2P);
    constexpr int NB_ROWS = 2 * DFF + 1280;
    const int r_lo = (which & 2) ? 0 : 2 * DFF, r_hi = (which & 1) ? NB_ROWS : 2 * DFF;
    for (int it0 = r_lo + (bi * 8 + wave) * 2; it0 < r_hi; it0 += nb * 8 * 2) {
        u32x4 q0[2], q1[2]; const float* shp[2]; float* outp[2]; int ldo[2];
#pragma unroll
        for (int e = 0; e < 2; ++e) { int n = it0 + e; const bool isgu = n < 2 * DFF; if (!isgu) n -= 2 * DFF;
            const bf16_t* wrow = (const bf16_t*)(ws + WS_WB + (size_t)l * 22 * MiB) + (isgu ? WL_GU : WL_IN) + (size_t)n * DM; shp[e] = MOD + (size_t)l * 5 * NMOD * DM + (isgu ? 3 : 0) * DM;
            outp[e] = isgu ? BIAS2P + (size_t)l * 5 * 2 * DFF + n : BIAS1P + (size_t)l * 5 * 1280 + n; ldo[e] = isgu ? 2 * DFF : 1280;
            q0[e] = *(const u32x4*)(wrow + lane * 16); q1[e] = *(const u32x4*)(wrow + lane * 16 + 8); }
        float accr[2][5];
#pragma unroll
        for (int e = 0; e < 2; ++e) { float w[16];
#pragma unroll
            for (int j = 0; j < 4; ++j) { w[2 * j] = __uint_as_float(q0[e][j] << 16); w[2 * j + 1] = __uint_as_float(q0[e][j] & 0xffff0000u); w[8 + 2 * j] = __uint_as_float(q1[e][j] << 16); w[9 + 2 * j] = __uint_as_float(q1[e][j] & 0xffff0000u); }
#pragma unroll
            for (int r = 0; r < 5; ++r) { const float* sv = shp[e] + (size_t)r * NMOD * DM + lane * 16; float acc = 0.f;
#pragma unroll
                for (int j = 0; j < 4; ++j) { const f32x4 s4 = ld4(sv + 4 * j); acc += (s4[0] * w[4 * j] + s4[1] * w[4 * j + 1]) + (s4[2] * w[4 * j + 2] + s4[3] * w[4 * j + 3]); }
                accr[e][r] = acc; } }
#pragma unroll
        for (int e = 0; e < 2; ++e)
#pragma unroll
            for (int r = 0; r < 5; ++r) { const float t = wave_sum(accr[e][r]); if (lane == 0) outp[e][(size_t)r * ldo[e]] = t; }
    }
}

__global__ void __launch_bounds__(512, 2) mk_fwd(MkArgs a) {
    extern __shared__ __attribute__((aligned(16))) unsigned char lds_raw[];
    LAS unsigned char* lds = (LAS unsigned char*)lds_raw; LAS unsigned char* xl = lds + MK_XL_OFF;
    const int ph_lo = a.ph_lo, ph_hi = a.ph_hi;
#define IN(k) (ph_lo <= (k) && (k) < ph_hi)
    volatile LAS unsigned* bst = (volatile LAS unsigned*)(lds + MK_XL_OFF + 8192);
    if (threadIdx.x < 4) bst[threadIdx.x] = 0u;
    __syncthreads();
    XcdBarrier gbar; gbar.bar = (unsigned*)a.ws; gbar.x = 0; gbar.st = bst;
    if (ph_hi - ph_lo > 1) gbar = xcd_barrier_post((unsigned*)a.ws, bst);
#define GRID_BAR(k) do { if (IN(k) && IN((k) + 1)) xcd_barrier(gbar); } while (0)
#define LANE_IDS() int tid = threadIdx.x; asm volatile("" : "+v"(tid)); const int lane = tid & 63, wave = __builtin_amdgcn_readfirstlane(tid >> 6); const int G = gridDim.x; const int gw = blockIdx.x * 8 + wave, NGW = G * 8; (void)lane; (void)gw; (void)NGW
    if (IN(PH_P0A)) {
        LANE_IDS(); KargPtr kp = KARG(); unsigned char* ws = kp->ws;
        {   LAS float* sl = (LAS float*)lds; LAS float* part = (LAS float*)(lds + 20480);
            float* MOD = (float*)(ws + WS_MOD); const float* cc = kp->in[1]; const float* cctx = kp->in[3]; const float* w_ada = kp->in[6]; const float* b_ada = kp->in[7];
            for (int i = tid; i < 5 * DM; i += 512) { const int mr = i >> 10, k = i & 1023; const float v = mr < 4 ? cc[mr * DM + k] : cctx[k]; sl[i] = silu_f(v); }
            __syncthreads();
            for (int strip = blockIdx.x; strip < DEPTH * 128; strip += G) { const int l = strip >> 7, n0 = (strip & 127) * 48;
                const int kg = tid / 12, c4 = tid % 12;
                if (tid < 504) { f32x4 acc[5];
#pragma unroll
                    for (int r = 0; r < 5; ++r) acc[r] = (f32x4){0.f, 0.f, 0.f, 0.f};
                    const float* wp = w_ada + (size_t)l * DM * (NMOD * DM) + n0 + c4 * 4;
#pragma unroll 13
                    for (int k = kg; k < DM; k += 42) { const f32x4 w = ld4(wp + (size_t)k * (NMOD * DM));
#pragma unroll
                        for (int r = 0; r < 5; ++r) acc[r] += w * sl[r * DM + k]; }
#pragma unroll
                    for (int r = 0; r < 5; ++r) *(LAS f32x4*)(part + (kg * 5 + r) * 48 + c4 * 4) = acc[r]; }
                __syncthreads();
                if (tid < 240) { const int r = tid / 48, c = tid % 48; float sum = 0.f;
#pragma unroll 6
                    for (int q = 0; q < 42; ++q) sum += part[(q * 5 + r) * 48 + c];
                    MOD[((size_t)l * 5 + r) * (NMOD * DM) + n0 + c] = sum + b_ada[l * NMOD * DM + n0 + c]; }
                __syncthreads(); }
        }
        if (blockIdx.x == 0) { float* ROPE = (float*)(ws + WS_ROPE); const int pos = tid >> 3, i = tid & 7;
            const float inv = (float)exp2(-(double)i / 8.0 * 13.287712379549449); const float ang = (float)pos * inv;
            double sn, cs; sincos_d((double)ang, sn, cs); ROPE[tid * 2] = (float)cs; ROPE[tid * 2 + 1] = (float)sn; }
        __syncthreads();
        weight_prep(kp, ws, 0, (int)blockIdx.x, G, lds, tid, 1);
    }
    GRID_BAR(PH_P0A);
    if (IN(PH_P0B)) {
        LANE_IDS(); KargPtr kp = KARG(); unsigned char* ws = kp->ws;
        const float* MOD = (const float*)(ws + WS_MOD);
        bias_items(ws, 0, (int)blockIdx.x, G, tid, 1);
        float* RSQ1 = (float*)(ws + WS_RSQ1); bf16_t* XG = (bf16_t*)(ws + WS_XG);
        const float* xin = kp->in[0]; const float* cin = kp->in[2]; const float* norm1_g = kp->in[4]; const float* sc = MOD + 1 * DM;
        for (int r0 = gw * 4; r0 < R; r0 += NGW * 4) {
            f32x4 v[4][4], gg[4], s4[4];
            const float* scr_ = sc + (size_t)mrow_of(r0) * (NMOD * DM);
#pragma unroll
            for (int j = 0; j < 4; ++j) { gg[j] = ld4(norm1_g + j * 256 + lane * 4); s4[j] = ld4(scr_ + j * 256 + lane * 4); }
#pragma unroll
            for (int e = 0; e < 4; ++e) { const int r = r0 + e; const float* xr = r < RL ? xin + (size_t)r * DM : cin + (size_t)(r - RL) * DM;
#pragma unroll
                for (int j = 0; j < 4; ++j) v[e][j] = ld4(xr + j * 256 + lane * 4); }
#pragma unroll
            for (int j = 0; j < 4; ++j) gg[j] = gg[j] * (s4[j] + 1.f);
            float ssv[4][4];
#pragma unroll
            for (int e = 0; e < 4; ++e) { const int r = r0 + e;
#pragma unroll
                for (int j = 0; j < 4; ++j) { const int k = j * 256 + lane * 4;
                    ssv[e][j] = (v[e][j][0] * v[e][j][0] + v[e][j][1] * v[e][j][1]) + (v[e][j][2] * v[e][j][2] + v[e][j][3] * v[e][j][3]);
                    const f32x4 z = v[e][j] * gg[j]; *(u32x2*)(XG + (size_t)r * DM + k) = (u32x2){cvt_pk_bf16(z[0], z[1]), cvt_pk_bf16(z[2], z[3])}; } }
#pragma unroll
            for (int e = 0; e < 4; ++e) {
#pragma unroll
                for (int j = 0; j < 4; ++j) ssv[e][j] = wave_sum(ssv[e][j]);
                if (lane == 0) *(f32x4*)(RSQ1 + (size_t)(r0 + e) * 4) = (f32x4){ssv[e][0], ssv[e][1], ssv[e][2], ssv[e][3]}; }
        }
    }
    GRID_BAR(PH_P0B);
    constexpr int NCTXU = 16;
#pragma unroll 1
    for (int l = 0; l < DEPTH; ++l) {
        const int pb = PH_L0 + l * PH_PER_LAYER; const int Mrows = (l == 0) ? R : RL;
        if (IN(pb + PH_G1)) {
            KargPtr kp = KARG(); unsigned char* ws = kp->ws; const bf16_t* WB = (const bf16_t*)(ws + WS_WB + (size_t)l * 22 * MiB); const int G = gridDim.x;
            EpiG1 E{(const float*)(ws + WS_RSQ1), (const float*)(ws + WS_BIAS1P) + (size_t)l * 5 * 1280, kp->in[9] + l * 256, kp->in[14] + l * 256, kp->in[16] + l * 128,
                    (bf16_t*)(ws + WS_U), (bf16_t*)(ws + WS_VT), (bf16_t*)(ws + WS_BW), (bf16_t*)(ws + WS_QA), (bf16_t*)(ws + WS_KVA), (float*)(ws + WS_KR)};
            if (l == 0) {
                pg8::Gemm g{(const bf16_t*)(ws + WS_XG), WB + WL_IN, R, 1280, DM}; pg8::StaticOrder S; S.init(R, 1280, G, BLK());
                pg8::gemm_phase(lds, xl, g, S, E);
                const int busy2 = (R / 256) * 5 > G ? (R / 256) * 5 - G : 0;
                if ((int)blockIdx.x >= busy2) { int tid_ = threadIdx.x; asm volatile("" : "+v"(tid_)); weight_prep(kp, ws, 0, (int)blockIdx.x - busy2, G - busy2, lds, tid_, 2); }
            } else {
                pg8::Gemm g{(const bf16_t*)(ws + WS_XG), WB + WL_IN, RL, 1280, DM}; pg8::StaticOrder S; S.init(RL, 1280, G - NCTXU, BLK() - NCTXU);
                pg8::gemm_phase(lds, xl, g, S, E);
                const bf16_t* WBp = (const bf16_t*)(ws + WS_WB + (size_t)(l - 1) * 22 * MiB); const float* MOD = (const float*)(ws + WS_MOD); const float* modp = MOD + (size_t)(l - 1) * 5 * NMOD * DM;
                pg8::Gemm g6{(const bf16_t*)(ws + WS_ACT), WBp + WL_DN, R, DM, DFF}; pg8::ListOrder S6{0, NCTXU, 16, 64, 4, 0};
                EpiRes E6{kp->out, (float*)(ws + WS_XC), (const float*)kp->out, (const float*)(ws + WS_XC), modp + 5 * DM, (float*)(ws + WS_RSQ1), (bf16_t*)(ws + WS_XG), kp->in[4] + l * DM, MOD + (size_t)l * 5 * NMOD * DM + 1 * DM, 1, 0};
                pg8::gemm_phase(lds, xl, g6, S6, E6);
            }
        }
        GRID_BAR(pb + PH_G1);
        if (IN(pb + PH_G2)) {
            LANE_IDS(); KargPtr kp = KARG(); unsigned char* ws = kp->ws; const bf16_t* WB = (const bf16_t*)(ws + WS_WB + (size_t)l * 22 * MiB);
            const bf16_t* Uq = (const bf16_t*)(ws + WS_U); const bf16_t* VTq = (const bf16_t*)(ws + WS_VT); const bf16_t* BWq = (const bf16_t*)(ws + WS_BW); const bf16_t* QAq = (const bf16_t*)(ws + WS_QA);
            const bf16_t* KVAq = (const bf16_t*)(ws + WS_KVA); const float* KRq = (const float*)(ws + WS_KR); const float* ROPEq = (const float*)(ws + WS_ROPE);
            bf16_t* Qo = (bf16_t*)(ws + WS_Q); bf16_t* Ko = (bf16_t*)(ws + WS_K); bf16_t* Vo = (bf16_t*)(ws + WS_V); bf16_t* MIX = (bf16_t*)(ws + WS_MIX);
            const int nc7 = (l > 0) ? 32 : 0;
            if ((int)blockIdx.x < nc7) {
                pg8::Gemm g{(const bf16_t*)(ws + WS_XG), WB + WL_IN, R, 1280, DM}; pg8::ListOrder S7{(int)blockIdx.x & ~3, 4, 4, 64, 4, 4};
                EpiG1 E7{(const float*)(ws + WS_RSQ1), (const float*)(ws + WS_BIAS1P) + (size_t)l * 5 * 1280, kp->in[9] + l * 256, kp->in[14] + l * 256, kp->in[16] + l * 128,
                         (bf16_t*)(ws + WS_U), (bf16_t*)(ws + WS_VT), (bf16_t*)(ws + WS_BW), (bf16_t*)(ws + WS_QA), (bf16_t*)(ws + WS_KVA), (float*)(ws + WS_KR)};
                pg8::gemm_phase(lds, xl, g, S7, E7);
                asm volatile("s_waitcnt vmcnt(0)" ::: "memory"); __syncthreads();
                __builtin_amdgcn_fence(__ATOMIC_ACQUIRE, "agent"); asm volatile("s_waitcnt vmcnt(0)" ::: "memory"); __syncthreads();
                { int ln = lane; asm volatile("" : "+v"(ln)); g2::kv_item(KVAq, KRq, WB + WL_KVB, kp->in[19] + l * QKH, ROPEq, Ko, Vo, RL + ((int)blockIdx.x & 3) * 256 + ((int)blockIdx.x >> 2) * 32, wave, ln); }
            } else {
            const int bi2 = (int)blockIdx.x - nc7, nb2 = G - nc7;
            for (int pi = bi2; pi < Mrows / 64; pi += nb2) g2::pool_block(BWq, kp->in[13] + l * 256, MIX, pi * 64, lds, tid);
            const int nQ = 0  , nKV = (Mrows / 32) * NH, nSP = (Mrows / 128) * 8, nAll = nQ + nKV + nSP;
            for (int it = bi2 * 8 + wave; it < nAll; it += nb2 * 8) { int r = it; int ln = lane; asm volatile("" : "+v"(ln));
                if (r < nQ) { g2::q_item<1>(QAq, WB + WL_QB, kp->in[18] + l * QKH, ROPEq, Qo, (r >> 3) * 32, r & 7, ln); continue; } r -= nQ;
                if (r < nKV) { g2::kv_item(KVAq, KRq, WB + WL_KVB, kp->in[19] + l * QKH, ROPEq, Ko, Vo, (r >> 3) * 32, r & 7, ln); continue; } r -= nKV;
                g2::sp_item(VTq, WB + WL_SP, kp->in[11] + l * 4 * 128, Uq, MIX, r >> 3, (r >> 1) & 3, r & 1, ln);
            }
            }
        }
        GRID_BAR(pb + PH_G2);
        if (IN(pb + PH_G3)) {
            KargPtr kp = KARG(); unsigned char* ws = kp->ws; const int G = gridDim.x;
            const bf16_t* WBq = (const bf16_t*)(ws + WS_WB + (size_t)l * 22 * MiB) + WL_QB; const bf16_t* Kp = (const bf16_t*)(ws + WS_K); const bf16_t* Vp = (const bf16_t*)(ws + WS_V); bf16_t* MIX = (bf16_t*)(ws + WS_MIX);
            const int vcu = (G % 8 == 0) ? ((int)blockIdx.x % 8) * (G / 8) + (int)blockIdx.x / 8 : (int)blockIdx.x;
            const int nun = NB * NH * 16 + (l == 0 ? NB * NH : 0);
            for (int un = vcu; un < nun; un += G) {
                int bh, row0, seq;
                if (un < NB * NH * 16) { int v;
                    if (G == 256) { const int c_ = un % G, st = un / G; v = ((4 * (c_ >> 5) + 2 * st + ((c_ & 31) >> 4)) << 4) | (c_ & 15); }
                    else { const int per = ((NB * NH * 16) % G == 0) ? (NB * NH * 16) / G : 0; v = per ? (un % G) * per + un / G : un; }
                    bh = v >> 4; row0 = (bh >> 3) * SEQ + (v & 15) * 256; seq = NKEY; }
                else { bh = un - NB * NH * 16; row0 = RL + (bh >> 3) * CTXL; seq = CTXL; }
                const int h = bh & 7;
                att::attn_unit((const bf16_t*)(ws + WS_QA), WBq + ((size_t)(h * 3) * 16 * 64) * 8, kp->in[18] + l * QKH, (const float*)(ws + WS_ROPE), row0, Kp + (size_t)bh * NKEY * QKH, Vp + (size_t)bh * NKEY * VD, MIX + (size_t)row0 * DM + 512 + h * 64, seq, lds);
            }
            if (l == 0 && vcu >= NB * NH && G > NB * NH) { int tid_ = threadIdx.x; asm volatile("" : "+v"(tid_)); bias_items(ws, 0, vcu - NB * NH, G - NB * NH, tid_, 2); }
        }
        GRID_BAR(pb + PH_G3);
        if (IN(pb + PH_G4)) {
            KargPtr kp = KARG(); unsigned char* ws = kp->ws; const bf16_t* WB = (const bf16_t*)(ws + WS_WB + (size_t)l * 22 * MiB); const int G = gridDim.x;
            const float* modl = (const float*)(ws + WS_MOD) + (size_t)l * 5 * NMOD * DM;
            pg8::Gemm g{(const bf16_t*)(ws + WS_MIX), WB + WL_OUT, RL, DM, DM}; pg8::StaticOrder S; S.init(RL, DM, G, BLK());
            EpiRes E{kp->out, (float*)(ws + WS_XC), l == 0 ? kp->in[0] : (const float*)kp->out, l == 0 ? kp->in[2] : (const float*)(ws + WS_XC), modl + 2 * DM, (float*)(ws + WS_RSQ2), (bf16_t*)(ws + WS_XG), kp->in[5] + l * DM, modl + 4 * DM, 1, 0};
            pg8::gemm_phase(lds, xl, g, S, E);
        }
        GRID_BAR(pb + PH_G4);
        if (IN(pb + PH_G5)) {
            KargPtr kp = KARG(); unsigned char* ws = kp->ws; const bf16_t* WB = (const bf16_t*)(ws + WS_WB + (size_t)l * 22 * MiB); const int G = gridDim.x;
            pg8::Gemm g{(const bf16_t*)(ws + WS_XG), WB + WL_GU, RL, 2 * DFF, DM}; pg8::StaticOrder S; S.init(RL, 2 * DFF, G, BLK());
            EpiGU E{(bf16_t*)(ws + WS_ACT), (const float*)(ws + WS_RSQ2), (const float*)(ws + WS_BIAS2P) + (size_t)l * 5 * 2 * DFF};
            pg8::gemm_phase(lds, xl, g, S, E);
            if (l == 0) {
                const float* modl = (const float*)(ws + WS_MOD) + (size_t)l * 5 * NMOD * DM;
                pg8::Gemm g4{(const bf16_t*)(ws + WS_MIX), WB + WL_OUT, R, DM, DM}; pg8::ListOrder S4{G - NCTXU, NCTXU, 16, 64, 4, 0};
                EpiRes E4{kp->out, (float*)(ws + WS_XC), kp->in[0], kp->in[2], modl + 2 * DM, (float*)(ws + WS_RSQ2), (bf16_t*)(ws + WS_XG), kp->in[5] + l * DM, modl + 4 * DM, 1, 0};
                pg8::gemm_phase(lds, xl, g4, S4, E4);
                const int nun5 = (RL / 256) * 22, rem = nun5 % G; const int lo = (rem > 0 && rem < G - NCTXU) ? rem : 0;
                if ((int)blockIdx.x >= lo && (int)blockIdx.x < G - NCTXU) { int tid_ = threadIdx.x; asm volatile("" : "+v"(tid_)); weight_prep(kp, ws, l + 1, (int)blockIdx.x - lo, G - NCTXU - lo, lds, tid_, 3); }
            }
        }
        GRID_BAR(pb + PH_G5);
        if (IN(pb + PH_G6)) {
            KargPtr kp = KARG(); unsigned char* ws = kp->ws; const bf16_t* WB = (const bf16_t*)(ws + WS_WB + (size_t)l * 22 * MiB); const int G = gridDim.x;
            const float* MOD = (const float*)(ws + WS_MOD); const float* modl = MOD + (size_t)l * 5 * NMOD * DM;
            pg8::Gemm g{(const bf16_t*)(ws + WS_ACT), WB + WL_DN, RL, DM, DFF}; pg8::StaticOrder S; S.init(RL, DM, G, BLK());
            const int nx = l + 1 < DEPTH;
            EpiRes E{kp->out, (float*)(ws + WS_XC), (const float*)kp->out, (const float*)(ws + WS_XC), modl + 5 * DM, (float*)(ws + WS_RSQ1), (bf16_t*)(ws + WS_XG), kp->in[4] + (nx ? (l + 1) * DM : 0), MOD + (size_t)(nx ? l + 1 : 0) * 5 * NMOD * DM + 1 * DM, nx, 0};
            pg8::gemm_phase(lds, xl, g, S, E);
            if (nx) {
                const int n5 = 88 < G ? 88 : G;
                pg8::Gemm g5{(const bf16_t*)(ws + WS_XG), WB + WL_GU, R, 2 * DFF, DM}; pg8::ListOrder S5{0, n5, 88, 64, 4, 0};
                EpiGU E5{(bf16_t*)(ws + WS_ACT), (const float*)(ws + WS_RSQ2), (const float*)(ws + WS_BIAS2P) + (size_t)l * 5 * 2 * DFF};
                pg8::gemm_phase(lds, xl, g5, S5, E5);
                const int lo = n5 < G ? n5 : 0;
                if ((int)blockIdx.x >= lo) { int tid_ = threadIdx.x; asm volatile("" : "+v"(tid_)); bias_items(ws, l + 1, (int)blockIdx.x - lo, G - lo, tid_, 3); }
            }
        }
        GRID_BAR(pb + PH_G6);
    }
#undef IN
}

extern "C" void kernel_launch(void* const* d_in, const int* in_sizes, int n_in, void* d_out, int out_size, void* d_ws, size_t ws_size, hipStream_t stream) {
    if (n_in != 23 || ws_size < 256 * MiB || out_size != RL * DM) { fprintf(stderr, "kernel_launch: unexpected shapes (n_in %d, out %d, ws %zu)\n", n_in, out_size, ws_size); return; }
    unsigned char* ws = (unsigned char*)d_ws;
    static int grid = 0;
    if (grid == 0) {
        int dev = 0, cus = 0, per_cu = 0;
        if (hipGetDevice(&dev) != hipSuccess || hipDeviceGetAttribute(&cus, hipDeviceAttributeMultiprocessorCount, dev) != hipSuccess) { fprintf(stderr, "device query failed\n"); return; }
        if (hipFuncSetAttribute((const void*)mk_fwd, hipFuncAttributeMaxDynamicSharedMemorySize, MK_LDS) != hipSuccess) { fprintf(stderr, "hipFuncSetAttribute failed\n"); return; }
        if (hipOccupancyMaxActiveBlocksPerMultiprocessor(&per_cu, (const void*)mk_fwd, 512, MK_LDS) != hipSuccess || per_cu < 1) { fprintf(stderr, "occupancy query: %d\n", per_cu); (void)hipGetLastError(); return; }
        if (cus < 64) { fprintf(stderr, "kernel_launch: %d CUs: the phase program needs at least 64 workgroups\n", cus); return; }
        grid = cus;
    }
    MkArgs ma{}; for (int i = 0; i < 23; ++i) ma.in[i] = (const float*)d_in[i]; ma.out = (float*)d_out; ma.ws = ws;
#define MK(lo, hi) do { ma.ph_lo = (lo); ma.ph_hi = (hi); hipLaunchKernelGGL(mk_fwd, dim3(grid), dim3(512), MK_LDS, stream, ma); } while (0)
    if (hipMemsetAsync(ws, 0, 65536, stream) != hipSuccess) { fprintf(stderr, "memset failed\n"); return; }
    MK(0, PH_END);
}
```

Before: 1.460 ms.

## Split-K context down-projection, deepen prefetch pipelines, add XCD-local barriers, restage VT stores

Makes many independent changes to the persistent megakernel. The context-token down-projection is split across two CU groups, with a partial-sum buffer and flag handoff between them. Register prefetch depth in the small MFMA kernels (q_b, kv_b, spatial) goes from double to triple/quad buffering, with rope/bias/U loads hoisted before the loops. The VT transposed write is staged through LDS so it becomes 16-byte stores, the epilogue prefetch is removed, and the ada modulation GEMM is spread across two phases. Some grid barriers in layer 1 are replaced with XCD-local barriers and attention work is remapped. This risks higher register pressure, spin-wait stalls and subtle synchronization errors.

```diff
diff --git a/kernel.hip b/kernel.hip
--- a/kernel.hip
+++ b/kernel.hip
@@ -92,7 +92,7 @@
 __host__ __device__ __forceinline__ void stage_rc(int b, int& Rr, int& C) { const int st = b / 1024, sb = b % 1024, swz = sb ^ (((sb >> 9) & 1) << 5); Rr = (st >> 1) * 16 + swz / 64; C = (st & 1) * 32 + (swz % 64) / 2; }
 __host__ __device__ __forceinline__ int perm32(int rho) { const int n = rho >> 4, i = rho & 15; return 8 * (i >> 2) + 4 * n + (i & 3); }
 struct Unit { int pm, pn; };
-struct Gemm { const bf16_t* A; const bf16_t* Bt; int M, N, K; };
+struct Gemm { const bf16_t* A; const bf16_t* Bt; int M, N, K; int ldk = 0; };
 struct ListOrder {
     int cu0, ncu, nunits, base_pm, npm, base_pn;
     __device__ bool next(int i, Unit& u) const {
@@ -115,13 +115,13 @@
 __device__ __forceinline__ void gemm_phase(LAS unsigned char* lds, LAS unsigned char* xl, const Gemm g, const Sched& S, const Epi& E) {
     int tid = threadIdx.x; asm volatile("" : "+v"(tid));
     const int wid = __builtin_amdgcn_readfirstlane(tid >> 6), lane = tid & 63, wr = wid >> 2, wc = wid & 3, fr = lane & 15, fq = lane >> 4;
-    const int K = g.K, nt = K / BK;
+    const int K = g.K, nt = K / BK, LD = g.ldk ? g.ldk : g.K;
     unsigned voffA[2], voffB[2];
 #pragma unroll
     for (int i = 0; i < 2; ++i) { int Rr, C; stage_rc(tid * 16 + i * 8192, Rr, C); const int Rb = (Rr & ~31) + perm32(Rr & 31);
-        voffA[i] = (unsigned)(Rr * K + C) * 2u; voffB[i] = (unsigned)(Rb * K + C) * 2u; }
+        voffA[i] = (unsigned)(Rr * LD + C) * 2u; voffB[i] = (unsigned)(Rb * LD + C) * 2u; }
     const size_t kstep = (size_t)(BK * 2);
-    const size_t hstep = (size_t)HALF * K * 2;
+    const size_t hstep = (size_t)HALF * LD * 2;
     const size_t tstep = 2 * hstep;
     const unsigned ldsw = (unsigned)wid * 1024u;
     const int aoff = lds_byte(wr * 64 + fr, fq * 8), boff = lds_byte(wc * 32 + fr, fq * 8);
@@ -139,7 +139,6 @@
 #define PG8_SCHED __builtin_amdgcn_sched_barrier(0)
     Unit cur, nxt; int ui = 0;
     if (!S.next(0, cur)) return;
-    E.prefetch(cur, tid, xl + 8192 + 256 + wid * 256);
     f32x4 acc[2][2][4][2];
 #pragma unroll
     for (int a = 0; a < 2; ++a)
@@ -201,7 +200,6 @@
 __device__ __forceinline__ f32x4 ld4(const float* p) { return *(const f32x4*)p; }
 struct EpiGU {
     bf16_t* ACT; const float* RSQ; const float* BIAS;
-    __device__ __forceinline__ void prefetch(const pg8::Unit&, int, LAS unsigned char*) const {}
     __device__ __forceinline__ void operator()(f32x4 (&acc)[2][2][4][2], const pg8::Unit& u, int wr, int wc, int fr, int fq, LAS unsigned char*) const {
         const int row0 = u.pm * 256 + wr * 64 + fr; const int mr = mrow_of(u.pm * 256);
         const float* bb = BIAS + (size_t)mr * (2 * DFF) + u.pn * 256 + wc * 32 + 8 * fq;
@@ -226,12 +224,28 @@
 };
 struct EpiRes {
     float* XL; float* XC; const float* XLr; const float* XCr; const float* gate; float* RSQ; bf16_t* XG; const float* ng; const float* nsc; int do_next; int pad;
-    __device__ __forceinline__ void prefetch(const pg8::Unit& u, int tid, LAS unsigned char* dump) const {
-        const float* xrbase = u.pm < 64 ? XLr + (size_t)(u.pm * 256) * DM : XCr + (size_t)(u.pm * 256 - RL) * DM;
-#pragma unroll
-        for (int j = 0; j < 4; ++j) { const int id = j * 512 + tid; __builtin_amdgcn_global_load_lds((const unsigned*)(xrbase + (size_t)(id >> 3) * DM + u.pn * 256 + (id & 7) * 32), (LAS unsigned*)dump, 4, 0, 0); }
-    }
+    float* part = nullptr; unsigned* flag = nullptr;
     __device__ __forceinline__ void operator()(f32x4 (&acc)[2][2][4][2], const pg8::Unit& u, int wr, int wc, int fr, int fq, LAS unsigned char* xl) const {
+        if (pad != 0) {
+            int tid_ = threadIdx.x; asm volatile("" : "+v"(tid_));
+            const int un = (u.pm & 3) + 4 * u.pn;
+            float* pp = part + (size_t)un * (32 * 2048) + tid_ * 4; unsigned* fl = flag + un * 16;
+            if (pad == 1) {
+#pragma unroll
+                for (int e = 0; e < 32; ++e) *(f32x4*)(pp + e * 2048) = acc[e >> 4][(e >> 3) & 1][(e >> 1) & 3][e & 1];
+                asm volatile("s_waitcnt vmcnt(0)" ::: "memory"); __builtin_amdgcn_s_barrier();
+                if (tid_ == 0) { __builtin_amdgcn_fence(__ATOMIC_RELEASE, "agent"); __hip_atomic_store(fl, 1u, __ATOMIC_RELAXED, __HIP_MEMORY_SCOPE_AGENT); }
+                return;
+            }
+            if (tid_ == 0) { unsigned sp = 0; while (__hip_atomic_load(fl, __ATOMIC_RELAXED, __HIP_MEMORY_SCOPE_AGENT) == 0u && ++sp < (1u << 22)) __builtin_amdgcn_s_sleep(1); }
+            __builtin_amdgcn_s_barrier(); __builtin_amdgcn_fence(__ATOMIC_ACQUIRE, "agent");
+#pragma unroll
+            for (int c8 = 0; c8 < 4; ++c8) { f32x4 pv[8];
+#pragma unroll
+                for (int e = 0; e < 8; ++e) pv[e] = *(const f32x4*)(pp + (c8 * 8 + e) * 2048);
+#pragma unroll
+                for (int e = 0; e < 8; ++e) { const int q = c8 * 8 + e; acc[q >> 4][(q >> 3) & 1][(q >> 1) & 3][q & 1] += pv[e]; } }
+        }
         const int mr = mrow_of(u.pm * 256); const int col0 = u.pn * 256 + wc * 32 + 8 * fq; const int rl0 = wr * 64 + fr;
         float* xbase = u.pm < 64 ? XL + (size_t)(u.pm * 256) * DM : XC + (size_t)(u.pm * 256 - RL) * DM;
         const float* xrbase = u.pm < 64 ? XLr + (size_t)(u.pm * 256) * DM : XCr + (size_t)(u.pm * 256 - RL) * DM;
@@ -267,7 +281,7 @@
         }
         if (do_next) {
             asm volatile("s_waitcnt lgkmcnt(0)" ::: "memory"); __builtin_amdgcn_s_barrier(); asm volatile("" ::: "memory");
-            const int tid = threadIdx.x;
+            int tid = threadIdx.x; asm volatile("" : "+v"(tid));
             if (tid < 256) { const f32x4 p = *(const LAS f32x4*)(P + tid * 4); RSQ[(size_t)(u.pm * 256 + tid) * 4 + u.pn] = (p[0] + p[1]) + (p[2] + p[3]); }
         }
     }
@@ -283,7 +297,6 @@
 struct EpiG1 {
     const float* RSQ; const float* BIAS; const float* sgu_g; const float* qa_g; const float* kva_g;
     bf16_t* U; bf16_t* VT; bf16_t* BW; bf16_t* QA; bf16_t* KVA; float* KR;
-    __device__ __forceinline__ void prefetch(const pg8::Unit&, int, LAS unsigned char*) const {}
 #define G1_PACK(v0, v1) (u32x4){cvt_pk_bf16((v0)[0], (v0)[1]), cvt_pk_bf16((v0)[2], (v0)[3]), cvt_pk_bf16((v1)[0], (v1)[1]), cvt_pk_bf16((v1)[2], (v1)[3])}
 #define G1_SS(v) (((v)[0] * (v)[0] + (v)[1] * (v)[1]) + ((v)[2] * (v)[2] + (v)[3] * (v)[3]))
     __device__ __forceinline__ void operator()(f32x4 (&acc)[2][2][4][2], const pg8::Unit& u, int wr, int wc, int fr, int fq, LAS unsigned char* xl) const {
@@ -341,17 +354,27 @@
                 if (fq == 0) P[(rl0 + ai * 128 + m * 16) * 4 + wc] = ss; }
         asm volatile("s_waitcnt lgkmcnt(0)" ::: "memory"); __builtin_amdgcn_s_barrier(); asm volatile("" ::: "memory");
         if (pn == 1) {
-#pragma unroll
-            for (int bj = 0; bj < 2; ++bj) { const f32x4 g0 = ld4(sgu_g + bj * 128 + cl), g1 = ld4(sgu_g + bj * 128 + cl + 4);
-#pragma unroll
-                for (int ai = 0; ai < 2; ++ai)
-#pragma unroll
-                    for (int m = 0; m < 4; ++m) { const int rl = rl0 + ai * 128 + m * 16; const int row = u.pm * 256 + rl;
-                        const f32x4 p = *(const LAS f32x4*)(P + rl * 4); const float rn = rsqrtf(((p[0] + p[1]) + (p[2] + p[3])) * (1.f / 256.f) + EPS);
-                        const f32x4 v0 = acc[ai][bj][m][0] * rn * g0, v1 = acc[ai][bj][m][1] * rn * g1;
-                        const int jrow = row & 127; bf16_t* vt = VT + ((((size_t)(row >> 7) * 8 + ((bj * 128 + cl) >> 5)) * 8 + (jrow >> 4)) * 64 + ((jrow >> 3) & 1) * 32 + ((bj * 128 + cl) & 31)) * 8 + (jrow & 7);
-#pragma unroll
-                        for (int i = 0; i < 4; ++i) { vt[(size_t)i * 8] = (bf16_t)(cvt_pk_bf16(v0[i], 0.f) & 0xffffu); vt[(size_t)(4 + i) * 8] = (bf16_t)(cvt_pk_bf16(v1[i], 0.f) & 0xffffu); } } }
+            const int wid_ = wr * 4 + wc; LAS unsigned char* W = xl + (wid_ < 3 ? 4096 + wid_ * 1280 : 8448 + (wid_ - 3) * 1280);
+            const int ln = fq * 16 + fr; LAS unsigned char* Ww = W + (fq * 4) * 80 + fr * 2; const LAS unsigned char* Wr = W + (ln >> 2) * 80 + (ln & 3) * 16;
+            const int cq = ln >> 2, jg = ln & 3;
+#pragma unroll
+            for (int ai = 0; ai < 2; ++ai) { float rn[4];
+#pragma unroll
+                for (int m = 0; m < 4; ++m) { const f32x4 p = *(const LAS f32x4*)(P + (rl0 + ai * 128 + m * 16) * 4); rn[m] = rsqrtf(((p[0] + p[1]) + (p[2] + p[3])) * (1.f / 256.f) + EPS); }
+#pragma unroll
+                for (int bj = 0; bj < 2; ++bj) { const f32x4 g0 = ld4(sgu_g + bj * 128 + cl), g1 = ld4(sgu_g + bj * 128 + cl + 4);
+#pragma unroll
+                    for (int mh = 0; mh < 2; ++mh)
+#pragma unroll
+                        for (int n = 0; n < 2; ++n) {
+#pragma unroll
+                            for (int mm = 0; mm < 2; ++mm) { const int m = 2 * mh + mm; const f32x4 v = acc[ai][bj][m][n] * rn[m] * (n ? g1 : g0);
+#pragma unroll
+                                for (int i = 0; i < 4; ++i) *(LAS bf16_t*)(Ww + i * 80 + mm * 32) = (bf16_t)(cvt_pk_bf16(v[i], 0.f) & 0xffffu); }
+                            asm volatile("s_waitcnt lgkmcnt(0)" ::: "memory");
+                            const u32x4 t = *(const LAS u32x4*)Wr;
+                            *(u32x4*)(VT + ((((size_t)(u.pm * 2 + ai) * 8 + bj * 4 + wc) * 8 + wr * 4 + mh * 2 + (jg >> 1)) * 64 + (jg & 1) * 32 + (cq >> 2) * 8 + 4 * n + (cq & 3)) * 8) = t;
+                            asm volatile("" ::: "memory"); } } }
         } else if (pn == 3) {
 #pragma unroll
             for (int bj = 0; bj < 2; ++bj) { const f32x4 g0 = ld4(qa_g + bj * 128 + cl), g1 = ld4(qa_g + bj * 128 + cl + 4);
@@ -469,18 +492,18 @@
 #pragma unroll
         for (int b = 0; b < 3; ++b) qa_[b] = f32x16{};
         const bf16_t* ap = QA + ((size_t)((row0 >> 5) + wid) * 16 * 64 + lane) * 8; const bf16_t* wp = WQh + (size_t)lane * 8;
-        bf16x8 fr[2][2][4];
+        bf16x8 fr[4][2][4];
 #define AQLOAD(S, g) do { _Pragma("unroll") for (int kk = 0; kk < 2; ++kk) { const int ks = 2 * (g) + kk; fr[S][kk][0] = *(const bf16x8*)(ap + (size_t)ks * 512); \
             _Pragma("unroll") for (int b = 0; b < 3; ++b) fr[S][kk][1 + b] = *(const bf16x8*)(wp + (size_t)(b * 16 + ks) * 512); } } while (0)
-        AQLOAD(0, 0);
+        AQLOAD(0, 0); AQLOAD(1, 1); AQLOAD(2, 2);
 #pragma unroll
         for (int g = 0; g < 8; ++g) {
-            if (g + 1 < 8) { if (g & 1) AQLOAD(0, g + 1); else AQLOAD(1, g + 1); }
+            if (g + 3 < 8) { if (((g + 3) & 3) == 0) AQLOAD(0, g + 3); else if (((g + 3) & 3) == 1) AQLOAD(1, g + 3); else if (((g + 3) & 3) == 2) AQLOAD(2, g + 3); else AQLOAD(3, g + 3); }
             __builtin_amdgcn_sched_barrier(0);
 #pragma unroll
             for (int kk = 0; kk < 2; ++kk)
 #pragma unroll
-                for (int b = 0; b < 3; ++b) qa_[b] = __builtin_amdgcn_mfma_f32_32x32x16_bf16(fr[g & 1][kk][1 + b], fr[g & 1][kk][0], qa_[b], 0, 0, 0);
+                for (int b = 0; b < 3; ++b) qa_[b] = __builtin_amdgcn_mfma_f32_32x32x16_bf16(fr[g & 3][kk][1 + b], fr[g & 3][kk][0], qa_[b], 0, 0, 0);
             __builtin_amdgcn_sched_barrier(0);
         }
 #undef AQLOAD
@@ -589,26 +612,28 @@
 #pragma unroll
     for (int b = 0; b < 4; ++b) acc[b] = f32x16{};
     const bf16_t* wp = WKV + ((size_t)(h * 4) * 8 * 64 + lane) * 8; const bf16_t* ap = KVA + ((size_t)(row0 >> 5) * 8 * 64 + lane) * 8;
-    bf16x8 fr[2][2][5];
+    const int row = row0 + r32; const bool lat = row < RL; const int bb = lat ? (row >> 12) : ((row - RL) >> 8), t = lat ? (row & 4095) : ((row - RL) & 255), key = lat ? CTXL + t : t;
+    float kr[16];
+    { const float* krp = KR + (size_t)(row0 + r32) * 32 + 16 * hi; f32x4 kv_[4];
+#pragma unroll
+      for (int q = 0; q < 4; ++q) kv_[q] = ld4(krp + 4 * q);
+#pragma unroll
+      for (int q = 0; q < 4; ++q) { kr[4 * q] = kv_[q][0]; kr[4 * q + 1] = kv_[q][1]; kr[4 * q + 2] = kv_[q][2]; kr[4 * q + 3] = kv_[q][3]; } }
+    bf16x8 fr[3][2][5];
 #define G2_KLOAD(S, g) do { _Pragma("unroll") for (int kk = 0; kk < 2; ++kk) { const int ks = 2 * (g) + kk; fr[S][kk][0] = *(const bf16x8*)(ap + (size_t)ks * 512); \
         _Pragma("unroll") for (int b = 0; b < 4; ++b) fr[S][kk][1 + b] = *(const bf16x8*)(wp + (size_t)(b * 8 + ks) * 512); } } while (0)
-    G2_KLOAD(0, 0);
+    G2_KLOAD(0, 0); G2_KLOAD(1, 1); G2_KLOAD(2, 2);
 #pragma unroll
     for (int g = 0; g < 4; ++g) {
-        if (g + 1 < 4) { if (g & 1) G2_KLOAD(0, g + 1); else G2_KLOAD(1, g + 1); }
         __builtin_amdgcn_sched_barrier(0);
 #pragma unroll
         for (int kk = 0; kk < 2; ++kk)
 #pragma unroll
-            for (int b = 0; b < 4; ++b) acc[b] = __builtin_amdgcn_mfma_f32_32x32x16_bf16(fr[g & 1][kk][1 + b], fr[g & 1][kk][0], acc[b], 0, 0, 0);
+            for (int b = 0; b < 4; ++b) acc[b] = __builtin_amdgcn_mfma_f32_32x32x16_bf16(fr[g % 3][kk][1 + b], fr[g % 3][kk][0], acc[b], 0, 0, 0);
         __builtin_amdgcn_sched_barrier(0);
+        if (g == 0) { G2_KLOAD(0, 3); __builtin_amdgcn_sched_barrier(0); }
     }
 #undef G2_KLOAD
-    const int row = row0 + r32; const bool lat = row < RL; const int bb = lat ? (row >> 12) : ((row - RL) >> 8), t = lat ? (row & 4095) : ((row - RL) & 255), key = lat ? CTXL + t : t;
-    float kr[16];
-    { const float* krp = KR + (size_t)row * 32 + 16 * hi;
-#pragma unroll
-      for (int q = 0; q < 4; ++q) { const f32x4 v = ld4(krp + 4 * q); kr[4 * q] = v[0]; kr[4 * q + 1] = v[1]; kr[4 * q + 2] = v[2]; kr[4 * q + 3] = v[3]; } }
     float ss = 0.f;
 #pragma unroll
     for (int b = 0; b < 2; ++b)
@@ -624,10 +649,14 @@
         for (int rq = 0; rq < 4; ++rq) { const int f0 = 32 * b + 8 * rq + 4 * hi; const f32x4 g = ld4(kn_g + f0);
             *(u32x2*)(ko + f0) = (u32x2){cvt_pk_bf16(acc[b][4 * rq] * rn * g[0], acc[b][4 * rq + 1] * rn * g[1]), cvt_pk_bf16(acc[b][4 * rq + 2] * rn * g[2], acc[b][4 * rq + 3] * rn * g[3])};
             *(u32x2*)(vo + f0) = (u32x2){cvt_pk_bf16(acc[2 + b][4 * rq], acc[2 + b][4 * rq + 1]), cvt_pk_bf16(acc[2 + b][4 * rq + 2], acc[2 + b][4 * rq + 3])}; }
+    f32x4 kgr[4], rp[4];
+    { const int pos = hi == 0 ? (t >> 6) : (t & 63);
+#pragma unroll
+      for (int q = 0; q < 4; ++q) { kgr[q] = ld4(kn_g + 64 + 16 * hi + 4 * q); rp[q] = ld4(ROPE + pos * 16 + 4 * q); } }
     unsigned pk[8];
 #pragma unroll
-    for (int q = 0; q < 8; ++q) { float x1 = kr[2 * q] * rn * kn_g[64 + 16 * hi + 2 * q], x2 = kr[2 * q + 1] * rn * kn_g[65 + 16 * hi + 2 * q];
-        if (lat) rope_pair(ROPE, t, 8 * hi + q, x1, x2);
+    for (int q = 0; q < 8; ++q) { float x1 = kr[2 * q] * rn * kgr[q >> 1][(2 * q) & 3], x2 = kr[2 * q + 1] * rn * kgr[q >> 1][(2 * q + 1) & 3];
+        if (lat) { const float cs0 = rp[q >> 1][(q & 1) * 2], cs1 = rp[q >> 1][(q & 1) * 2 + 1]; const float y1 = x1 * cs0 - x2 * cs1, y2 = x1 * cs1 + x2 * cs0; x1 = y1; x2 = y2; }
         pk[q] = cvt_pk_bf16(x1, x2); }
     *(u32x4*)(ko + 64 + 16 * hi) = (u32x4){pk[0], pk[1], pk[2], pk[3]}; *(u32x4*)(ko + 72 + 16 * hi) = (u32x4){pk[4], pk[5], pk[6], pk[7]};
 }
@@ -639,27 +668,34 @@
 #pragma unroll
         for (int ib = 0; ib < 2; ++ib) acc[cb][ib] = f32x16{};
     const bf16_t* vp = VT + (((size_t)chunk * 8 + 2 * h) * 8 * 64 + lane) * 8;     const bf16_t* wp = WSP + ((size_t)(h * 4 + 2 * ih) * 8 * 64 + lane) * 8;
-    bf16x8 fr[2][2][4];
+    u32x2 uu_[2][2][4]; float bias_[2];
+#pragma unroll
+    for (int ib = 0; ib < 2; ++ib) { const int i = 64 * ih + 32 * ib + r32; bias_[ib] = bsp[h * 128 + i]; const size_t row = (size_t)chunk * 128 + i;
+#pragma unroll
+        for (int cb = 0; cb < 2; ++cb)
+#pragma unroll
+            for (int rq = 0; rq < 4; ++rq) uu_[ib][cb][rq] = *(const u32x2*)(U + row * 256 + 64 * h + 32 * cb + 8 * rq + 4 * hi); }
+    bf16x8 fr[3][2][4];
 #define G2_SLOAD(S, g) do { _Pragma("unroll") for (int kk = 0; kk < 2; ++kk) { const int ks = 2 * (g) + kk; fr[S][kk][0] = *(const bf16x8*)(vp + (size_t)ks * 512); fr[S][kk][1] = *(const bf16x8*)(vp + (size_t)(8 + ks) * 512); \
         fr[S][kk][2] = *(const bf16x8*)(wp + (size_t)ks * 512); fr[S][kk][3] = *(const bf16x8*)(wp + (size_t)(8 + ks) * 512); } } while (0)
-    G2_SLOAD(0, 0);
+    G2_SLOAD(0, 0); G2_SLOAD(1, 1); G2_SLOAD(2, 2);
 #pragma unroll
     for (int g = 0; g < 4; ++g) {
-        if (g + 1 < 4) { if (g & 1) G2_SLOAD(0, g + 1); else G2_SLOAD(1, g + 1); }
         __builtin_amdgcn_sched_barrier(0);
 #pragma unroll
         for (int kk = 0; kk < 2; ++kk) {
-            acc[0][0] = __builtin_amdgcn_mfma_f32_32x32x16_bf16(fr[g & 1][kk][0], fr[g & 1][kk][2], acc[0][0], 0, 0, 0); acc[0][1] = __builtin_amdgcn_mfma_f32_32x32x16_bf16(fr[g & 1][kk][0], fr[g & 1][kk][3], acc[0][1], 0, 0, 0);
-            acc[1][0] = __builtin_amdgcn_mfma_f32_32x32x16_bf16(fr[g & 1][kk][1], fr[g & 1][kk][2], acc[1][0], 0, 0, 0); acc[1][1] = __builtin_amdgcn_mfma_f32_32x32x16_bf16(fr[g & 1][kk][1], fr[g & 1][kk][3], acc[1][1], 0, 0, 0); }
+            acc[0][0] = __builtin_amdgcn_mfma_f32_32x32x16_bf16(fr[g % 3][kk][0], fr[g % 3][kk][2], acc[0][0], 0, 0, 0); acc[0][1] = __builtin_amdgcn_mfma_f32_32x32x16_bf16(fr[g % 3][kk][0], fr[g % 3][kk][3], acc[0][1], 0, 0, 0);
+            acc[1][0] = __builtin_amdgcn_mfma_f32_32x32x16_bf16(fr[g % 3][kk][1], fr[g % 3][kk][2], acc[1][0], 0, 0, 0); acc[1][1] = __builtin_amdgcn_mfma_f32_32x32x16_bf16(fr[g % 3][kk][1], fr[g % 3][kk][3], acc[1][1], 0, 0, 0); }
         __builtin_amdgcn_sched_barrier(0);
+        if (g == 0) { G2_SLOAD(0, 3); __builtin_amdgcn_sched_barrier(0); }
     }
 #undef G2_SLOAD
 #pragma unroll
-    for (int ib = 0; ib < 2; ++ib) { const int i = 64 * ih + 32 * ib + r32; const float bias = bsp[h * 128 + i]; const size_t row = (size_t)chunk * 128 + i;
+    for (int ib = 0; ib < 2; ++ib) { const int i = 64 * ih + 32 * ib + r32; const float bias = bias_[ib]; const size_t row = (size_t)chunk * 128 + i;
 #pragma unroll
         for (int cb = 0; cb < 2; ++cb)
 #pragma unroll
-            for (int rq = 0; rq < 4; ++rq) { const int c = 64 * h + 32 * cb + 8 * rq + 4 * hi; const u32x2 uu = *(const u32x2*)(U + row * 256 + c);
+            for (int rq = 0; rq < 4; ++rq) { const int c = 64 * h + 32 * cb + 8 * rq + 4 * hi; const u32x2 uu = uu_[ib][cb][rq];
                 const float u0 = __uint_as_float(uu[0] << 16), u1 = __uint_as_float(uu[0] & 0xffff0000u), u2 = __uint_as_float(uu[1] << 16), u3 = __uint_as_float(uu[1] & 0xffff0000u);
                 *(u32x2*)(MIX + row * DM + c) = (u32x2){cvt_pk_bf16(u0 * (acc[cb][ib][4 * rq] + bias), u1 * (acc[cb][ib][4 * rq + 1] + bias)), cvt_pk_bf16(u2 * (acc[cb][ib][4 * rq + 2] + bias), u3 * (acc[cb][ib][4 * rq + 3] + bias))}; } }
 }
@@ -767,6 +803,9 @@
 #define XB_TOPGEN   3392
 #define XCD_BAR_WORDS 3456
 #define XB_SPIN_CAP (1u << 18)
+#define XB_MISM     160
+#define XB_LSUB(j)  (4096 + 64 * (j))
+#define XB_CTL(k)   (5632 + 64 * (k))
 __device__ __forceinline__ unsigned xb_ld(unsigned* p)              { return __hip_atomic_load(p, __ATOMIC_RELAXED, __HIP_MEMORY_SCOPE_AGENT); }
 __device__ __forceinline__ unsigned xb_add(unsigned* p, unsigned v) { return __hip_atomic_fetch_add(p, v, __ATOMIC_RELAXED, __HIP_MEMORY_SCOPE_AGENT); }
 __device__ __forceinline__ unsigned xb_xcc_id() { return (unsigned)__builtin_amdgcn_s_getreg((3 << 11) | 20) & 0xFu; }
@@ -775,7 +814,10 @@
 struct XcdBarrier { unsigned* bar; unsigned x; volatile LAS unsigned* st; };
 __device__ __forceinline__ XcdBarrier xcd_barrier_post(unsigned* bar, volatile LAS unsigned* st) {
     XcdBarrier b; b.bar = bar; b.x = xb_xcc_id(); b.st = st;
-    if (threadIdx.x == 0) (void)xb_add(&bar[XB_XCNT(b.x)], 1u);
+    if (threadIdx.x == 0) {
+        if (b.x != (blockIdx.x & 7u)) { const unsigned o = xb_add(&bar[XB_MISM], 1u); asm volatile("s_waitcnt vmcnt(0)" :: "v"(o) : "memory"); }
+        (void)xb_add(&bar[XB_XCNT(b.x)], 1u);
+    }
     return b;
 }
 __device__ __forceinline__ void xcd_barrier_complete(unsigned* bar, unsigned x, unsigned& nloc, unsigned& nx) {
@@ -820,6 +862,24 @@
     __syncthreads();
 }
 
+__device__ __forceinline__ void xcd_barrier_local(const XcdBarrier& b, int sig = -1, int wt = -1) {
+    asm volatile("s_waitcnt vmcnt(0)" ::: "memory");
+    __syncthreads();
+    if (threadIdx.x == 0) { unsigned ul = b.st[2]; if (ul == 0u) { ul = (xb_ld(&b.bar[XB_MISM]) == 0u && gridDim.x == 256u) ? 2u : 1u; b.st[2] = ul; } }
+    __syncthreads();
+    if (b.st[2] != 2u) { xcd_barrier(b); return; }
+    if (threadIdx.x == 0) {
+        unsigned* bar = b.bar; const unsigned nloc = b.st[0] > 0u ? b.st[0] : 1u;
+        const unsigned old = xb_add(&bar[XB_LSUB(b.x)], 1u); const unsigned target = (old / nloc + 1u) * nloc;
+        if (sig >= 0 && old + 1u == target) (void)xb_add(&bar[XB_CTL(sig)], 1u);
+        XB_SPIN(xb_ld(&bar[XB_LSUB(b.x)]) < target, bar);
+        if (wt >= 0) { const unsigned nx = b.st[1] > 0u ? b.st[1] : 1u; XB_SPIN(xb_ld(&bar[XB_CTL(wt)]) < nx, bar); }
+        __builtin_amdgcn_fence(__ATOMIC_ACQUIRE, "agent");
+        asm volatile("s_waitcnt vmcnt(0)" ::: "memory");
+    }
+    __syncthreads();
+}
+
 struct MkArgs { const float* in[23]; float* out; unsigned char* ws; int ph_lo, ph_hi; int dry, pad; };
 constexpr int MK_LDS = 147456;
 constexpr int MK_XL_OFF = 131072;
@@ -893,6 +953,32 @@
     }
 }
 
+__device__ __forceinline__ void mod_strips(KargPtr kp, unsigned char* ws, LAS unsigned char* lds, int tid, int l, int G) {
+    LAS float* sl = (LAS float*)lds; LAS float* part = (LAS float*)(lds + 20480);
+    float* MOD = (float*)(ws + WS_MOD); const float* cc = kp->in[1]; const float* cctx = kp->in[3]; const float* w_ada = kp->in[6]; const float* b_ada = kp->in[7];
+    __syncthreads();
+    for (int i = tid; i < 5 * DM; i += 512) { const int mr = i >> 10, k = i & 1023; const float v = mr < 4 ? cc[mr * DM + k] : cctx[k]; sl[i] = silu_f(v); }
+    __syncthreads();
+    for (int strip = blockIdx.x; strip < 128; strip += G) { const int n0 = strip * 48;
+        const int kg = tid / 12, c4 = tid % 12;
+        if (tid < 504) { f32x4 acc[5];
+#pragma unroll
+            for (int r = 0; r < 5; ++r) acc[r] = (f32x4){0.f, 0.f, 0.f, 0.f};
+            const float* wp = w_ada + (size_t)l * DM * (NMOD * DM) + n0 + c4 * 4;
+#pragma unroll 13
+            for (int k = kg; k < DM; k += 42) { const f32x4 w = ld4(wp + (size_t)k * (NMOD * DM));
+#pragma unroll
+                for (int r = 0; r < 5; ++r) acc[r] += w * sl[r * DM + k]; }
+#pragma unroll
+            for (int r = 0; r < 5; ++r) *(LAS f32x4*)(part + (kg * 5 + r) * 48 + c4 * 4) = acc[r]; }
+        __syncthreads();
+        if (tid < 240) { const int r = tid / 48, c = tid % 48; float sum = 0.f;
+#pragma unroll 6
+            for (int q = 0; q < 42; ++q) sum += part[(q * 5 + r) * 48 + c];
+            MOD[((size_t)l * 5 + r) * (NMOD * DM) + n0 + c] = sum + b_ada[l * NMOD * DM + n0 + c]; }
+        __syncthreads(); }
+}
+
 __global__ void __launch_bounds__(512, 2) mk_fwd(MkArgs a) {
     extern __shared__ __attribute__((aligned(16))) unsigned char lds_raw[];
     LAS unsigned char* lds = (LAS unsigned char*)lds_raw; LAS unsigned char* xl = lds + MK_XL_OFF;
@@ -904,46 +990,31 @@
     XcdBarrier gbar; gbar.bar = (unsigned*)a.ws; gbar.x = 0; gbar.st = bst;
     if (ph_hi - ph_lo > 1) gbar = xcd_barrier_post((unsigned*)a.ws, bst);
 #define GRID_BAR(k) do { if (IN(k) && IN((k) + 1)) xcd_barrier(gbar); } while (0)
+#define GRID_BAR_L(k) do { if (IN(k) && IN((k) + 1)) xcd_barrier_local(gbar); } while (0)
+#define GRID_BAR_LC(k, sig, wt) do { if (IN(k) && IN((k) + 1)) xcd_barrier_local(gbar, sig, wt); } while (0)
 #define LANE_IDS() int tid = threadIdx.x; asm volatile("" : "+v"(tid)); const int lane = tid & 63, wave = __builtin_amdgcn_readfirstlane(tid >> 6); const int G = gridDim.x; const int gw = blockIdx.x * 8 + wave, NGW = G * 8; (void)lane; (void)gw; (void)NGW
     if (IN(PH_P0A)) {
         LANE_IDS(); KargPtr kp = KARG(); unsigned char* ws = kp->ws;
-        {   LAS float* sl = (LAS float*)lds; LAS float* part = (LAS float*)(lds + 20480);
-            float* MOD = (float*)(ws + WS_MOD); const float* cc = kp->in[1]; const float* cctx = kp->in[3]; const float* w_ada = kp->in[6]; const float* b_ada = kp->in[7];
-            for (int i = tid; i < 5 * DM; i += 512) { const int mr = i >> 10, k = i & 1023; const float v = mr < 4 ? cc[mr * DM + k] : cctx[k]; sl[i] = silu_f(v); }
-            __syncthreads();
-            for (int strip = blockIdx.x; strip < DEPTH * 128; strip += G) { const int l = strip >> 7, n0 = (strip & 127) * 48;
-                const int kg = tid / 12, c4 = tid % 12;
-                if (tid < 504) { f32x4 acc[5];
-#pragma unroll
-                    for (int r = 0; r < 5; ++r) acc[r] = (f32x4){0.f, 0.f, 0.f, 0.f};
-                    const float* wp = w_ada + (size_t)l * DM * (NMOD * DM) + n0 + c4 * 4;
-#pragma unroll 13
-                    for (int k = kg; k < DM; k += 42) { const f32x4 w = ld4(wp + (size_t)k * (NMOD * DM));
-#pragma unroll
-                        for (int r = 0; r < 5; ++r) acc[r] += w * sl[r * DM + k]; }
-#pragma unroll
-                    for (int r = 0; r < 5; ++r) *(LAS f32x4*)(part + (kg * 5 + r) * 48 + c4 * 4) = acc[r]; }
-                __syncthreads();
-                if (tid < 240) { const int r = tid / 48, c = tid % 48; float sum = 0.f;
-#pragma unroll 6
-                    for (int q = 0; q < 42; ++q) sum += part[(q * 5 + r) * 48 + c];
-                    MOD[((size_t)l * 5 + r) * (NMOD * DM) + n0 + c] = sum + b_ada[l * NMOD * DM + n0 + c]; }
-                __syncthreads(); }
-        }
+        if ((int)blockIdx.x < 128) mod_strips(kp, ws, lds, tid, 0, G);
         if (blockIdx.x == 0) { float* ROPE = (float*)(ws + WS_ROPE); const int pos = tid >> 3, i = tid & 7;
             const float inv = (float)exp2(-(double)i / 8.0 * 13.287712379549449); const float ang = (float)pos * inv;
             double sn, cs; sincos_d((double)ang, sn, cs); ROPE[tid * 2] = (float)cs; ROPE[tid * 2 + 1] = (float)sn; }
         __syncthreads();
-        weight_prep(kp, ws, 0, (int)blockIdx.x, G, lds, tid, 1);
+        weight_prep(kp, ws, 0, ((int)blockIdx.x + G - (G >= 256 ? 128 : 0)) % G, G, lds, tid, 1);
     }
     GRID_BAR(PH_P0A);
     if (IN(PH_P0B)) {
         LANE_IDS(); KargPtr kp = KARG(); unsigned char* ws = kp->ws;
         const float* MOD = (const float*)(ws + WS_MOD);
-        bias_items(ws, 0, (int)blockIdx.x, G, tid, 1);
+        bias_items(ws, 0, ((int)blockIdx.x + G - (G >= 256 ? 128 : 0)) % G, G, tid, 1);
+        if ((int)blockIdx.x < 128) { int tid_ = threadIdx.x; asm volatile("" : "+v"(tid_)); mod_strips(kp, ws, lds, tid_, 1, G); }
         float* RSQ1 = (float*)(ws + WS_RSQ1); bf16_t* XG = (bf16_t*)(ws + WS_XG);
         const float* xin = kp->in[0]; const float* cin = kp->in[2]; const float* norm1_g = kp->in[4]; const float* sc = MOD + 1 * DM;
-        for (int r0 = gw * 4; r0 < R; r0 += NGW * 4) {
+        const int nlow = (G >= 256) ? 128 : 0, nvw = nlow * 8 + (G - nlow) * 16; const int bq = (int)blockIdx.x;
+#pragma unroll 1
+        for (int qv = 0; qv < (bq < nlow ? 1 : 2); ++qv)
+#pragma unroll 1
+        for (int r0 = (bq < nlow ? bq * 8 + wave : nlow * 8 + ((bq - nlow) * 8 + wave) * 2 + qv) * 4; r0 < R; r0 += nvw * 4) {
             f32x4 v[4][4], gg[4], s4[4];
             const float* scr_ = sc + (size_t)mrow_of(r0) * (NMOD * DM);
 #pragma unroll
@@ -983,11 +1054,14 @@
                 const int busy2 = (R / 256) * 5 > G ? (R / 256) * 5 - G : 0;
                 if ((int)blockIdx.x >= busy2) { int tid_ = threadIdx.x; asm volatile("" : "+v"(tid_)); weight_prep(kp, ws, 0, (int)blockIdx.x - busy2, G - busy2, lds, tid_, 2); }
             } else {
-                pg8::Gemm g{(const bf16_t*)(ws + WS_XG), WB + WL_IN, RL, 1280, DM}; pg8::StaticOrder S; S.init(RL, 1280, G - NCTXU, BLK() - NCTXU);
+                constexpr int NC6 = 2 * NCTXU;
+                pg8::Gemm g{(const bf16_t*)(ws + WS_XG), WB + WL_IN, RL, 1280, DM}; pg8::StaticOrder S; S.init(RL, 1280, G - NC6, BLK() - NC6);
                 pg8::gemm_phase(lds, xl, g, S, E);
                 const bf16_t* WBp = (const bf16_t*)(ws + WS_WB + (size_t)(l - 1) * 22 * MiB); const float* MOD = (const float*)(ws + WS_MOD); const float* modp = MOD + (size_t)(l - 1) * 5 * NMOD * DM;
-                pg8::Gemm g6{(const bf16_t*)(ws + WS_ACT), WBp + WL_DN, R, DM, DFF}; pg8::ListOrder S6{0, NCTXU, 16, 64, 4, 0};
-                EpiRes E6{kp->out, (float*)(ws + WS_XC), (const float*)kp->out, (const float*)(ws + WS_XC), modp + 5 * DM, (float*)(ws + WS_RSQ1), (bf16_t*)(ws + WS_XG), kp->in[4] + l * DM, MOD + (size_t)l * 5 * NMOD * DM + 1 * DM, 1, 0};
+                const int role = ((int)blockIdx.x >> 4) & 1;
+                pg8::Gemm g6{(const bf16_t*)(ws + WS_ACT) + role * (DFF / 2), WBp + WL_DN + role * (DFF / 2), R, DM, DFF / 2, DFF}; pg8::ListOrder S6{role * NCTXU, NCTXU, 16, 64, 4, 0};
+                EpiRes E6{kp->out, (float*)(ws + WS_XC), (const float*)kp->out, (const float*)(ws + WS_XC), modp + 5 * DM, (float*)(ws + WS_RSQ1), (bf16_t*)(ws + WS_XG), kp->in[4] + l * DM, MOD + (size_t)l * 5 * NMOD * DM + 1 * DM, 1, role ? 1 : 2,
+                          (float*)(ws + WS_Q), (unsigned*)(ws + 32768)};
                 pg8::gemm_phase(lds, xl, g6, S6, E6);
             }
         }
@@ -1026,7 +1100,7 @@
             for (int un = vcu; un < nun; un += G) {
                 int bh, row0, seq;
                 if (un < NB * NH * 16) { int v;
-                    if (G == 256) { const int c_ = un % G, st = un / G; v = ((4 * (c_ >> 5) + 2 * st + ((c_ & 31) >> 4)) << 4) | (c_ & 15); }
+                    if (G == 256) { const int c_ = un % G, st = un / G, x_ = c_ >> 5; v = ((((x_ >> 1) << 3) + 4 * st + ((c_ & 31) >> 3)) << 4) | (8 * (x_ & 1) + (c_ & 7)); }
                     else { const int per = ((NB * NH * 16) % G == 0) ? (NB * NH * 16) / G : 0; v = per ? (un % G) * per + un / G : un; }
                     bh = v >> 4; row0 = (bh >> 3) * SEQ + (v & 15) * 256; seq = NKEY; }
                 else { bh = un - NB * NH * 16; row0 = RL + (bh >> 3) * CTXL; seq = CTXL; }
@@ -1035,7 +1109,7 @@
             }
             if (l == 0 && vcu >= NB * NH && G > NB * NH) { int tid_ = threadIdx.x; asm volatile("" : "+v"(tid_)); bias_items(ws, 0, vcu - NB * NH, G - NB * NH, tid_, 2); }
         }
-        GRID_BAR(pb + PH_G3);
+        if (l == 0) GRID_BAR(pb + PH_G3); else GRID_BAR_LC(pb + PH_G3, 0, -1);
         if (IN(pb + PH_G4)) {
             KargPtr kp = KARG(); unsigned char* ws = kp->ws; const bf16_t* WB = (const bf16_t*)(ws + WS_WB + (size_t)l * 22 * MiB); const int G = gridDim.x;
             const float* modl = (const float*)(ws + WS_MOD) + (size_t)l * 5 * NMOD * DM;
@@ -1043,7 +1117,7 @@
             EpiRes E{kp->out, (float*)(ws + WS_XC), l == 0 ? kp->in[0] : (const float*)kp->out, l == 0 ? kp->in[2] : (const float*)(ws + WS_XC), modl + 2 * DM, (float*)(ws + WS_RSQ2), (bf16_t*)(ws + WS_XG), kp->in[5] + l * DM, modl + 4 * DM, 1, 0};
             pg8::gemm_phase(lds, xl, g, S, E);
         }
-        GRID_BAR(pb + PH_G4);
+        if (l == 0) GRID_BAR_L(pb + PH_G4); else GRID_BAR_LC(pb + PH_G4, -1, 0);
         if (IN(pb + PH_G5)) {
             KargPtr kp = KARG(); unsigned char* ws = kp->ws; const bf16_t* WB = (const bf16_t*)(ws + WS_WB + (size_t)l * 22 * MiB); const int G = gridDim.x;
             pg8::Gemm g{(const bf16_t*)(ws + WS_XG), WB + WL_GU, RL, 2 * DFF, DM}; pg8::StaticOrder S; S.init(RL, 2 * DFF, G, BLK());
@@ -1058,7 +1132,7 @@
                 if ((int)blockIdx.x >= lo && (int)blockIdx.x < G - NCTXU) { int tid_ = threadIdx.x; asm volatile("" : "+v"(tid_)); weight_prep(kp, ws, l + 1, (int)blockIdx.x - lo, G - NCTXU - lo, lds, tid_, 3); }
             }
         }
-        GRID_BAR(pb + PH_G5);
+        if (l == 0) GRID_BAR(pb + PH_G5); else GRID_BAR_L(pb + PH_G5);
         if (IN(pb + PH_G6)) {
             KargPtr kp = KARG(); unsigned char* ws = kp->ws; const bf16_t* WB = (const bf16_t*)(ws + WS_WB + (size_t)l * 22 * MiB); const int G = gridDim.x;
             const float* MOD = (const float*)(ws + WS_MOD); const float* modl = MOD + (size_t)l * 5 * NMOD * DM;
```

Measured after the change: 1.384 ms, median of 2. 5.2% less time.
